# Optimization experiments

Hardware: AMD Instinct MI355X
Metric: run time of the kernel (lower is better)

## Reference

```python
"""One inference step (prompt group + sample group) of a hybrid decoder trunk.

Per layer (Hymba-style parallel head groups, Conformer-style macaron FFNs, adaLN conditioning):
  x = x + 1/2 * gate1(c) * SwiGLU_1(adaLN_1(RMSNorm(x), c))
  x = x + gate2(c) * W_out [ HGRN2 heads | stick-breaking heads ](adaLN_2(RMSNorm(x), c))
  x = x + 1/2 * gate3(c) * SwiGLU_2(adaLN_3(RMSNorm(x), c))
followed by one final adaLN RMSNorm.
Both mixers read columns of ONE combined input projection and write into ONE output projection.

Inputs:
  x_prompt (BATCH, SEQ, D_MODEL), x_sample (DEC_BATCH, DEC_SEQ, D_MODEL)
  cache_k, cache_v (DEPTH, N_PHYS, PAGE_SIZE, N_HEADS_B, HEAD_DIM_B)  paged stick-breaking K/V pool
  state_hgrn (DEPTH, DEC_BATCH, N_HEADS_A, HEAD_DIM_A, HEAD_DIM_A)   HGRN2 recurrent state
  page_table (DEC_BATCH, PAST_LEN // PAGE_SIZE) int32
  c_prompt (BATCH, D_MODEL), c_sample (DEC_BATCH, D_MODEL) conditioning vectors
  weights (leading DEPTH axis for per-layer weights)
Outputs (tuple):
  y_prompt (BATCH, SEQ, D_MODEL)
  y_sample (DEC_BATCH, DEC_SEQ, D_MODEL)
  k_prompt, v_prompt (DEPTH, BATCH, SEQ, N_HEADS_B, HEAD_DIM_B)          new K/V rows (row layout of the pool)
  k_sample, v_sample (DEPTH, DEC_BATCH, DEC_SEQ, N_HEADS_B, HEAD_DIM_B)  new K/V rows
  s_prompt (DEPTH, BATCH, N_HEADS_A, HEAD_DIM_A, HEAD_DIM_A)            HGRN2 state after the prompt
  s_sample (DEPTH, DEC_BATCH, N_HEADS_A, HEAD_DIM_A, HEAD_DIM_A)        HGRN2 state after the new tokens
"""
import jax, jax.numpy as jnp
from jax import lax

D_MODEL = 2048
BATCH = 4
SEQ = 2048
DEPTH = 1
DEC_BATCH = 8
DEC_SEQ = 8
PAST_LEN = 16384
PAGE_SIZE = 128

D_MIX = D_MODEL
D_A = D_MIX // 2
D_B = D_MIX - D_A
HEAD_DIM_A = 128
N_HEADS_A = D_A // HEAD_DIM_A
HEAD_DIM_B = 128
N_HEADS_B = D_B // HEAD_DIM_B
D_IN = 4 * D_A + 3 * D_B
SPLITS = [D_A, 2 * D_A, 3 * D_A, 4 * D_A, 4 * D_A + D_B, 4 * D_A + 2 * D_B]
D_FF = 5632
GLA_CHUNK = 32
Q_BLOCK = 128
N_MOD = 9
SB_BIAS_INIT = -9.0
EPS = 1e-6


def rmsnorm(x, g):
    xf = x.astype(jnp.float32)
    y = xf * lax.rsqrt(jnp.mean(xf * xf, axis=-1, keepdims=True) + EPS)
    return (y * g.astype(jnp.float32)).astype(x.dtype)


def head_rmsnorm(o, g):
    of = o.astype(jnp.float32)
    y = of * lax.rsqrt(jnp.mean(of * of, axis=-1, keepdims=True) + EPS)
    return y.reshape(o.shape[0], o.shape[1], -1) * g.astype(jnp.float32)


def modulate(h, shift, scale):
    return h * (1.0 + scale[:, None, :]) + shift[:, None, :]


def swiglu(h, w_gate, w_up, w_down):
    return (jax.nn.silu(h @ w_gate) * (h @ w_up)) @ w_down


def forget_lower_bounds(lb_logits):
    logits = jnp.concatenate([lb_logits.astype(jnp.float32), jnp.zeros((1, lb_logits.shape[1]), jnp.float32)], axis=0)
    return jnp.cumsum(jax.nn.softmax(logits, axis=0), axis=0)[:lb_logits.shape[0]]


def gated_linear_recurrence(q, k, v, logf, s0, chunk):
    """S_t = diag(f_t) S_{t-1} + k_t v_t^T ; o_t = S_t^T q_t, chunkwise, exact per token.
    q, k, logf (B, T, H, DK); v (B, T, H, DV); s0 (B, H, DK, DV). float32."""
    B, T, H, DK = q.shape
    DV = v.shape[-1]
    n = T // chunk

    def to_chunks(a):
        return a.reshape(B, n, chunk, H, a.shape[-1]).transpose(1, 0, 2, 3, 4)

    causal = jnp.tril(jnp.ones((chunk, chunk), dtype=bool))

    def step(s, xs):
        qi, ki, vi, fi = xs
        b = jnp.cumsum(fi, axis=1)
        b_last = b[:, -1:]
        q_dec = qi * jnp.exp(b)
        k_inv = ki * jnp.exp(-b)
        k_end = ki * jnp.exp(b_last - b)
        a = jnp.einsum('bthk,bshk->bhts', q_dec, k_inv)
        a = jnp.where(causal, a, 0.0)
        o = jnp.einsum('bhts,bshv->bthv', a, vi) + jnp.einsum('bthk,bhkv->bthv', q_dec, s)
        s = jnp.exp(b_last[:, 0])[..., None] * s + jnp.einsum('bshk,bshv->bhkv', k_end, vi)
        return s, o

    s_fin, o = lax.scan(step, s0, (to_chunks(q), to_chunks(k), to_chunks(v), to_chunks(logf)))
    return o.transpose(1, 0, 2, 3, 4).reshape(B, T, H, DV), s_fin


def stick_breaking_block(q, k_segs, v_segs, q_pos, k_pos, bias):
    """q (B, Lq, H, D); key/value segments (B, Lk_i, H, D) in position order; strictly causal.
    A[t,s] = beta[t,s] * prod_{s<j<t} (1 - beta[t,j]), beta = sigmoid(q.k / sqrt(D) + bias_h)."""
    qf = q.astype(jnp.float32) * (HEAD_DIM_B ** -0.5)
    z = jnp.concatenate([jnp.einsum('bqhd,bkhd->bhqk', qf, kk.astype(jnp.float32)) for kk in k_segs], axis=-1)
    z = z + bias.astype(jnp.float32)[None, :, None, None]
    visible = k_pos[None, :] < q_pos[:, None]
    log1mb = jnp.where(visible, jax.nn.log_sigmoid(-z), 0.0)
    rev = lax.cumsum(log1mb, axis=3, reverse=True)
    a = jnp.exp(jnp.where(visible, z + rev, -jnp.inf))
    out = 0.0
    off = 0
    for vv in v_segs:
        L = vv.shape[1]
        out = out + jnp.einsum('bhqk,bkhd->bqhd', a[..., off:off + L], vv.astype(jnp.float32))
        off += L
    return out


def stick_breaking(q, k, v, k_past, v_past, bias):
    Tq = q.shape[1]
    past = 0 if k_past is None else k_past.shape[1]
    pos = jnp.arange(past + Tq, dtype=jnp.int32)
    outs = []
    for start in range(0, Tq, Q_BLOCK):
        end = min(start + Q_BLOCK, Tq)
        k_segs = ([] if k_past is None else [k_past]) + [k[:, :end]]
        v_segs = ([] if v_past is None else [v_past]) + [v[:, :end]]
        outs.append(stick_breaking_block(q[:, start:end], k_segs, v_segs,
                                         pos[past + start:past + end], pos[:past + end], bias))
    return jnp.concatenate(outs, axis=1)


def token_mixer(h, lb, s0, k_past, v_past, chunk, w_in, g_out_a, g_out_b, b_sb, w_out):
    B, T, _ = h.shape
    proj = h @ w_in
    q_a, f_a, i_a, g_a, q_b, k_b, v_b = jnp.split(proj, SPLITS, axis=-1)

    def heads_a(t):
        return t.reshape(B, T, N_HEADS_A, HEAD_DIM_A)

    def heads_b(t):
        return t.reshape(B, T, N_HEADS_B, HEAD_DIM_B)

    f = lb + (1.0 - lb) * jax.nn.sigmoid(f_a.astype(jnp.float32))
    o_a, s_fin = gated_linear_recurrence(
        heads_a(q_a.astype(jnp.float32)) * (HEAD_DIM_A ** -0.5),
        heads_a(1.0 - f), heads_a(i_a.astype(jnp.float32)), heads_a(jnp.log(f)),
        s0.astype(jnp.float32), chunk)
    o_a = head_rmsnorm(o_a, g_out_a).astype(h.dtype) * jax.nn.silu(g_a)

    kh, vh = heads_b(k_b), heads_b(v_b)
    o_b = head_rmsnorm(stick_breaking(heads_b(q_b), kh, vh, k_past, v_past, b_sb), g_out_b).astype(h.dtype)

    out = jnp.concatenate([o_a, o_b], axis=-1) @ w_out
    return out, s_fin.astype(s0.dtype), kh, vh


def decoder_layer(x, c, lb, s0, k_past, v_past, chunk,
                  norm_ffn1, norm_mix, norm_ffn2, w_mod, b_mod,
                  w_ffn1_gate, w_ffn1_up, w_ffn1_down,
                  w_in, g_out_a, g_out_b, b_sb, w_out,
                  w_ffn2_gate, w_ffn2_up, w_ffn2_down):
    mod = jax.nn.silu(c) @ w_mod + b_mod
    sh1, sc1, ga1, sh2, sc2, ga2, sh3, sc3, ga3 = jnp.split(mod, N_MOD, axis=-1)
    h = modulate(rmsnorm(x, norm_ffn1), sh1, sc1)
    x = x + 0.5 * ga1[:, None, :] * swiglu(h, w_ffn1_gate, w_ffn1_up, w_ffn1_down)
    h = modulate(rmsnorm(x, norm_mix), sh2, sc2)
    m, s_fin, k_new, v_new = token_mixer(h, lb, s0, k_past, v_past, chunk, w_in, g_out_a, g_out_b, b_sb, w_out)
    x = x + ga2[:, None, :] * m
    h = modulate(rmsnorm(x, norm_ffn2), sh3, sc3)
    x = x + 0.5 * ga3[:, None, :] * swiglu(h, w_ffn2_gate, w_ffn2_up, w_ffn2_down)
    return x, s_fin, k_new, v_new


def final_norm(x, c, norm_final, w_final_mod, b_final_mod):
    shift, scale = jnp.split(jax.nn.silu(c) @ w_final_mod + b_final_mod, 2, axis=-1)
    return modulate(rmsnorm(x, norm_final), shift, scale)


def setup_inputs(seed: int = 0) -> dict:
    key = jax.random.key(seed)
    it = iter(jax.random.split(key, 40))

    def nrm(shape, std):
        return std * jax.random.normal(next(it), shape, dtype=jnp.float32)

    n_pages = PAST_LEN // PAGE_SIZE
    n_used = DEC_BATCH * n_pages
    n_phys = n_used + max(1, n_used // 4)
    page_table = jax.random.permutation(next(it), n_phys)[:n_used].reshape(DEC_BATCH, n_pages).astype(jnp.int32)
    sd = D_MODEL ** -0.5
    return {
        "x_prompt": nrm((BATCH, SEQ, D_MODEL), 1.0),
        "x_sample": nrm((DEC_BATCH, DEC_SEQ, D_MODEL), 1.0),
        "cache_k": nrm((DEPTH, n_phys, PAGE_SIZE, N_HEADS_B, HEAD_DIM_B), 1.0),
        "cache_v": nrm((DEPTH, n_phys, PAGE_SIZE, N_HEADS_B, HEAD_DIM_B), 1.0),
        "state_hgrn": nrm((DEPTH, DEC_BATCH, N_HEADS_A, HEAD_DIM_A, HEAD_DIM_A), 0.4),
        "page_table": page_table,
        "c_prompt": nrm((BATCH, D_MODEL), 1.0),
        "c_sample": nrm((DEC_BATCH, D_MODEL), 1.0),
        "lb_logits": nrm((DEPTH, D_A), 0.1),
        "norm_ffn1": 1.0 + nrm((DEPTH, D_MODEL), 0.02),
        "norm_mix": 1.0 + nrm((DEPTH, D_MODEL), 0.02),
        "norm_ffn2": 1.0 + nrm((DEPTH, D_MODEL), 0.02),
        "w_mod": nrm((DEPTH, D_MODEL, N_MOD * D_MODEL), 0.5 * sd),
        "b_mod": nrm((DEPTH, N_MOD * D_MODEL), 0.02),
        "w_ffn1_gate": nrm((DEPTH, D_MODEL, D_FF), sd),
        "w_ffn1_up": nrm((DEPTH, D_MODEL, D_FF), sd),
        "w_ffn1_down": nrm((DEPTH, D_FF, D_MODEL), D_FF ** -0.5),
        "w_in": nrm((DEPTH, D_MODEL, D_IN), sd),
        "g_out_a": 1.0 + nrm((DEPTH, D_A), 0.02),
        "g_out_b": 1.0 + nrm((DEPTH, D_B), 0.02),
        "b_sb": SB_BIAS_INIT + nrm((DEPTH, N_HEADS_B), 0.1),
        "w_out": nrm((DEPTH, D_MIX, D_MODEL), D_MIX ** -0.5),
        "w_ffn2_gate": nrm((DEPTH, D_MODEL, D_FF), sd),
        "w_ffn2_up": nrm((DEPTH, D_MODEL, D_FF), sd),
        "w_ffn2_down": nrm((DEPTH, D_FF, D_MODEL), D_FF ** -0.5),
        "norm_final": 1.0 + nrm((D_MODEL,), 0.02),
        "w_final_mod": nrm((D_MODEL, 2 * D_MODEL), 0.5 * sd),
        "b_final_mod": nrm((2 * D_MODEL,), 0.02),
    }


def reference(x_prompt, x_sample, cache_k, cache_v, state_hgrn, page_table, c_prompt, c_sample,
              lb_logits, norm_ffn1, norm_mix, norm_ffn2, w_mod, b_mod,
              w_ffn1_gate, w_ffn1_up, w_ffn1_down, w_in, g_out_a, g_out_b, b_sb, w_out,
              w_ffn2_gate, w_ffn2_up, w_ffn2_down, norm_final, w_final_mod, b_final_mod):
    lbs = forget_lower_bounds(lb_logits)
    xp, xs = x_prompt, x_sample
    n_dec = x_sample.shape[0]
    s0_prompt = jnp.zeros((x_prompt.shape[0], N_HEADS_A, HEAD_DIM_A, HEAD_DIM_A), x_prompt.dtype)
    chunk_prompt = min(GLA_CHUNK, x_prompt.shape[1])
    chunk_sample = x_sample.shape[1]
    kp_l, vp_l, sp_l, ks_l, vs_l, ss_l = [], [], [], [], [], []
    for l in range(DEPTH):
        lw = (norm_ffn1[l], norm_mix[l], norm_ffn2[l], w_mod[l], b_mod[l],
              w_ffn1_gate[l], w_ffn1_up[l], w_ffn1_down[l],
              w_in[l], g_out_a[l], g_out_b[l], b_sb[l], w_out[l],
              w_ffn2_gate[l], w_ffn2_up[l], w_ffn2_down[l])
        xp, sp, kp, vp = decoder_layer(xp, c_prompt, lbs[l], s0_prompt, None, None, chunk_prompt, *lw)
        k_past = jnp.take(cache_k[l], page_table, axis=0).reshape(n_dec, -1, N_HEADS_B, HEAD_DIM_B)
        v_past = jnp.take(cache_v[l], page_table, axis=0).reshape(n_dec, -1, N_HEADS_B, HEAD_DIM_B)
        xs, ss, ks, vs = decoder_layer(xs, c_sample, lbs[l], state_hgrn[l], k_past, v_past, chunk_sample, *lw)
        kp_l.append(kp); vp_l.append(vp); sp_l.append(sp)
        ks_l.append(ks); vs_l.append(vs); ss_l.append(ss)
    y_prompt = final_norm(xp, c_prompt, norm_final, w_final_mod, b_final_mod)
    y_sample = final_norm(xs, c_sample, norm_final, w_final_mod, b_final_mod)
    k_prompt = jnp.stack(kp_l)
    v_prompt = jnp.stack(vp_l)
    k_sample = jnp.stack(ks_l)
    v_sample = jnp.stack(vs_l)
    s_prompt = jnp.stack(sp_l)
    s_sample = jnp.stack(ss_l)
    return (y_prompt, y_sample, k_prompt, v_prompt, k_sample, v_sample, s_prompt, s_sample)
```

## Files before the change

### kernel.hip

```cpp
#include <hip/hip_runtime.h>
#include <cstdio>
#include <cstdint>

constexpr int DM = 2048, SEQ = 2048, NB = 4, MP = NB * SEQ  , DECB = 8, DECT = 8, MS = DECB * DECT  ;
constexpr int MREAL = MP + MS  , MPAD = 8448  ;
constexpr int DFF = 5632, DIN = 7168, NMODC = 9 * DM  , NFMODC = 2 * DM;
constexpr int DA = 1024, NHEAD = 8, HD = 128, PAST = 16384, PAGE = 128, NPAGES = PAST / PAGE  ;
constexpr float EPS = 1e-6f, QSCALE = 0.08838834764831845f  ;
constexpr float LOG2E = 1.4426950408889634f, LN2 = 0.6931471805599453f;
constexpr size_t OFF_YP = 0, OFF_YS = OFF_YP + (size_t)MP * DM, OFF_KP = OFF_YS + (size_t)MS * DM, OFF_VP = OFF_KP + (size_t)MP * DA,
                 OFF_KS = OFF_VP + (size_t)MP * DA, OFF_VS = OFF_KS + (size_t)MS * DA, OFF_SP = OFF_VS + (size_t)MS * DA,
                 OFF_SS = OFF_SP + (size_t)NB * NHEAD * HD * HD, OUT_TOTAL = OFF_SS + (size_t)DECB * NHEAD * HD * HD;
enum { I_XP = 0, I_XS, I_CK, I_CV, I_ST, I_PT, I_CP, I_CS, I_LB, I_N1, I_NM, I_N2, I_WMOD, I_BMOD, I_WG1, I_WU1, I_WD1, I_WIN, I_GOA, I_GOB, I_BSB, I_WOUT,
       I_WG2, I_WU2, I_WD2, I_NF, I_WFM, I_BFM, N_IN };
constexpr size_t MiB = 1u << 20;
constexpr size_t WS_CTL = 0, CTL_BYTES = 1 * MiB;
constexpr size_t WS_MOD = 1 * MiB;
constexpr size_t WS_FMOD = 2 * MiB;
constexpr size_t WS_LBV = 3 * MiB;
constexpr size_t WS_WGU1 = 4 * MiB, WS_WD1 = 48 * MiB, WS_WIN = 70 * MiB, WS_WOUT = 98 * MiB, WS_WGU2 = 106 * MiB, WS_WD2 = 150 * MiB;
constexpr size_t WS_XN = 172 * MiB;
constexpr size_t WS_H = 206 * MiB;
constexpr size_t WS_X = 298 * MiB;
constexpr size_t WS_QA = 364 * MiB, WS_IA = 381 * MiB, WS_GA = 398 * MiB, WS_QB = 415 * MiB, WS_KB = 432 * MiB, WS_VB = 449 * MiB;
constexpr size_t WS_LF = 466 * MiB;
constexpr size_t WS_OM = 500 * MiB;
constexpr size_t WS_PART = 534 * MiB;
constexpr size_t WS_END = 700 * MiB;

#define GAS __attribute__((address_space(1)))
#define LAS __attribute__((address_space(3)))
typedef unsigned short bf16;
typedef unsigned v4u __attribute__((ext_vector_type(4)));
typedef unsigned v2u __attribute__((ext_vector_type(2)));
typedef float f32x4 __attribute__((ext_vector_type(4)));
typedef float f32x2 __attribute__((ext_vector_type(2)));
typedef short bf16x8 __attribute__((ext_vector_type(8)));

struct Args { const void* in[N_IN]; float* out; unsigned char* ws; };

__device__ __forceinline__ unsigned f2bf(float f) { unsigned u = __builtin_bit_cast(unsigned, f); return (u + 0x7fffu + ((u >> 16) & 1u)) >> 16; }
__device__ __forceinline__ unsigned pk2(float lo, float hi) { return f2bf(lo) | (f2bf(hi) << 16); }
__device__ __forceinline__ float bf2f(unsigned short b) { return __builtin_bit_cast(float, (unsigned)b << 16); }
__device__ __forceinline__ float bflo(unsigned w) { return __builtin_bit_cast(float, w << 16); }
__device__ __forceinline__ float bfhi(unsigned w) { return __builtin_bit_cast(float, w & 0xffff0000u); }
__device__ __forceinline__ float sigmoid_f(float x) { return __builtin_amdgcn_rcpf(1.f + __expf(-x)); }
__device__ __forceinline__ float silu_f(float x) { return x * sigmoid_f(x); }
__device__ __forceinline__ int mod_row(int r) { const int s = 4 + ((r - MP) >> 3); return r < MP ? (r >> 11) : (s > 11 ? 11 : s); }
__device__ __forceinline__ float wave_sum(float v) {
#pragma unroll
    for (int o = 1; o < 64; o <<= 1) v += __shfl_xor(v, o);
    return v;
}
__device__ __forceinline__ int tid_opaque() { int t = (int)threadIdx.x; asm volatile("" : "+v"(t)); return t; }
#define LDS_WAIT() asm volatile("s_waitcnt lgkmcnt(0)" ::: "memory")
#define VM_WAIT() asm volatile("s_waitcnt vmcnt(0)" ::: "memory")

namespace pg8 {
#define PG8_LAS __attribute__((address_space(3)))
typedef unsigned short bf16_t;
typedef short bf16x8 __attribute__((ext_vector_type(8)));
typedef float f32x4 __attribute__((ext_vector_type(4)));
typedef unsigned u32x4 __attribute__((ext_vector_type(4)));
constexpr int BM = 256, BK = 64, HALF = 128, HTB = HALF * BK * 2  , STAGE_BYTES = 8 * HTB, NXCD = 8, WGM = 8;

__host__ __device__ __forceinline__ int lds_byte(int r, int c) { const int st = (r >> 4) * 2 + (c >> 5), rr = r & 15, cc = c & 31, ob = rr * 64 + cc * 2; return st * 1024 + (ob ^ (((ob >> 9) & 1) << 5)); }
__host__ __device__ __forceinline__ void stage_rc(int b, int& R, int& C) { const int st = b / 1024, sb = b % 1024, swz = sb ^ (((sb >> 9) & 1) << 5); R = (st >> 1) * 16 + swz / 64; C = (st & 1) * 32 + (swz % 64) / 2; }
__host__ __device__ __forceinline__ int perm32(int rho) { const int n = rho >> 4, i = rho & 15; return 8 * (i >> 2) + 4 * n + (i & 3); }

struct Unit { int pm, pn; };
struct Gemm { const bf16_t* A; const bf16_t* Bt; int M, N, K; };

struct StaticOrder {
    int nM, nN, nwg, G, c;
    __host__ __device__ void init(int M, int N, int G_, int c_) { nM = M / BM; nN = N / BM; nwg = nM * nN; G = G_; c = c_; }
    __host__ __device__ bool next(int i, Unit& u) const {
        const long L = (long)i * G + c; if (L >= nwg) return false;
        int wgid = (int)L; { const int q = nwg / NXCD, r = nwg % NXCD, xcd = wgid % NXCD, off = wgid / NXCD; wgid = (xcd < r ? xcd * (q + 1) : r * (q + 1) + (xcd - r) * q) + off; }
        const int nig = WGM * nN, gid = wgid / nig, fm = gid * WGM, gsz = (nM - fm) < WGM ? (nM - fm) : WGM;
        u.pm = fm + ((wgid % nig) % gsz); u.pn = (wgid % nig) / gsz; return true;
    }
    __device__ __forceinline__ void a_ready(const Unit&) const {}
    __device__ __forceinline__ void done(const Unit&) const {}
};


__device__ __forceinline__ unsigned cvt_pk_bf16(float lo, float hi) { unsigned r; asm volatile("v_cvt_pk_bf16_f32 %0, %1, %2" : "=v"(r) : "v"(lo), "v"(hi)); return r; }

struct EpiSwiGLU {
    static constexpr bool PERM = true, AFTER_DRAIN = false;
    bf16_t* H; int ldh;
    __device__ __forceinline__ void operator()(const f32x4 (&acc)[2][2][4][2], const Unit& u, int wr, int wc, int fr, int fq) const {
        const int row0 = u.pm * BM + wr * 64 + fr, col0 = u.pn * HALF + wc * 32 + 8 * fq;
#pragma unroll
        for (int ai = 0; ai < 2; ++ai)
#pragma unroll
            for (int m = 0; m < 4; ++m) {
                const f32x4 g0 = acc[ai][0][m][0], g1 = acc[ai][0][m][1], u0 = acc[ai][1][m][0], u1 = acc[ai][1][m][1];
                float v[8];
#pragma unroll
                for (int j = 0; j < 4; ++j) { v[j] = silu_f(g0[j]) * u0[j]; v[4 + j] = silu_f(g1[j]) * u1[j]; }
                u32x4 w; w.x = cvt_pk_bf16(v[0], v[1]); w.y = cvt_pk_bf16(v[2], v[3]); w.z = cvt_pk_bf16(v[4], v[5]); w.w = cvt_pk_bf16(v[6], v[7]);
                *(u32x4*)(H + (size_t)(row0 + ai * HALF + m * 16) * ldh + col0) = w;
            }
    }
};
struct EpiResid {
    static constexpr bool PERM = false, AFTER_DRAIN = false;
    const float* xp; const float* xs; float* X; const float* gate; float scale;
    __device__ __forceinline__ void operator()(const f32x4 (&acc)[2][2][4][2], const Unit& u, int wr, int wc, int fr, int fq) const {
        const int col0 = u.pn * BM + wc * 32 + 4 * fq;
#pragma unroll
        for (int ai = 0; ai < 2; ++ai)
#pragma unroll
            for (int m = 0; m < 4; ++m) {
                const int row = u.pm * BM + ai * HALF + wr * 64 + m * 16 + fr;
                if (row < MREAL) {
                    const float* base = xp ? (row < MP ? xp + (size_t)row * DM : xs + (size_t)(row - MP) * DM) : X + (size_t)row * DM;
                    const float* gr = gate + (size_t)mod_row(row) * NMODC;
#pragma unroll
                    for (int bj = 0; bj < 2; ++bj)
#pragma unroll
                        for (int n = 0; n < 2; ++n) { const int c = col0 + bj * HALF + n * 16;
                            const f32x4 gv = *(const f32x4*)(gr + c), bv = *(const f32x4*)(base + c);
                            *(f32x4*)(X + (size_t)row * DM + c) = bv + (gv * scale) * acc[ai][bj][m][n]; }
                }
            }
    }
};
struct EpiProj {
    static constexpr bool PERM = true, AFTER_DRAIN = false;
    unsigned char* ws; float* LF; float* out; const float* lbv;
    template <int MODE> __device__ __forceinline__ void run(const f32x4 (&acc)[2][2][4][2], const Unit& u, int wr, int wc, int fr, int fq, bf16_t* B, float s, size_t offp, size_t offs) const {
        const int cb = (u.pn & 3) * BM + wc * 32 + 8 * fq;
#pragma unroll
        for (int ai = 0; ai < 2; ++ai)
#pragma unroll
            for (int m = 0; m < 4; ++m) {
                const int row = u.pm * BM + ai * HALF + wr * 64 + m * 16 + fr;
#pragma unroll
                for (int bj = 0; bj < 2; ++bj) {
                    const int c = cb + bj * HALF; const size_t o = (size_t)row * DA + c;
                    f32x4 v0 = acc[ai][bj][m][0], v1 = acc[ai][bj][m][1];
                    if constexpr (MODE == 1) {
                        const f32x4 l0 = *(const f32x4*)(lbv + c), l1 = *(const f32x4*)(lbv + c + 4);
#pragma unroll
                        for (int j = 0; j < 4; ++j) { v0[j] = __builtin_amdgcn_logf(l0[j] + (1.f - l0[j]) * sigmoid_f(v0[j])); v1[j] = __builtin_amdgcn_logf(l1[j] + (1.f - l1[j]) * sigmoid_f(v1[j])); }
                        *(f32x4*)(LF + o) = v0; *(f32x4*)(LF + o + 4) = v1;
                    } else {
                        if constexpr (MODE == 3) {
                            if (row < MREAL) { float* dst = row < MP ? out + offp + o : out + offs + (o - (size_t)MP * DA); *(f32x4*)dst = v0; *(f32x4*)(dst + 4) = v1; }
                        }
                        if constexpr (MODE == 0) { v0 = v0 * s; v1 = v1 * s; }
                        if constexpr (MODE == 2) {
#pragma unroll
                            for (int j = 0; j < 4; ++j) { v0[j] = silu_f(v0[j]); v1[j] = silu_f(v1[j]); }
                        }
                        u32x4 w; w.x = cvt_pk_bf16(v0[0], v0[1]); w.y = cvt_pk_bf16(v0[2], v0[3]); w.z = cvt_pk_bf16(v1[0], v1[1]); w.w = cvt_pk_bf16(v1[2], v1[3]);
                        *(u32x4*)(B + o) = w;
                    }
                }
            }
    }
    __device__ __forceinline__ void operator()(const f32x4 (&acc)[2][2][4][2], const Unit& u, int wr, int wc, int fr, int fq) const {
        const int rng = u.pn >> 2;
        bf16_t* B = (bf16_t*)(ws + WS_QA + (size_t)(rng == 0 ? 0 : rng - 1) * (WS_IA - WS_QA));
        if (rng == 1) run<1>(acc, u, wr, wc, fr, fq, nullptr, 1.f, 0, 0);
        else if (rng == 3) run<2>(acc, u, wr, wc, fr, fq, B, 1.f, 0, 0);
        else if (rng >= 5) run<3>(acc, u, wr, wc, fr, fq, B, 1.f, rng == 5 ? OFF_KP : OFF_VP, rng == 5 ? OFF_KS : OFF_VS);
        else run<0>(acc, u, wr, wc, fr, fq, B, rng == 2 ? 1.f : (rng == 4 ? QSCALE * LOG2E : QSCALE), 0, 0);
    }
};
template <class Epi, class Sched, bool ALIGN_EPI = false, bool SP2 = false>
__device__ __forceinline__ void gemm_phase(PG8_LAS unsigned char* lds, const Gemm g, const Sched& S, const Epi& E) {
    const int tid = tid_opaque(), wid = __builtin_amdgcn_readfirstlane(tid >> 6), lane = tid & 63, wr = wid >> 2, wc = wid & 3, fr = lane & 15, fq = lane >> 4;
    const int K = g.K, nt = K / BK;
    unsigned voffA[2], voffB[2];
#pragma unroll
    for (int i = 0; i < 2; ++i) { int R, C; stage_rc(tid * 16 + i * 8192, R, C); const int Rb = Epi::PERM ? ((R & ~31) + perm32(R & 31)) : R;
        voffA[i] = (unsigned)(R * K + C) * 2u; voffB[i] = (unsigned)(Rb * K + C) * 2u; }
    const size_t kstep = (size_t)(BK * 2);
    const size_t hstep = (size_t)HALF * K * 2;
    const size_t tstep = 2 * hstep;
    const unsigned ldsw = (unsigned)wid * 1024u;
    const int aoff = lds_byte(wr * 64 + fr, fq * 8), boff = lds_byte(wc * 32 + fr, fq * 8);
#define PG8_SA(b, h) (((b) * 2 + (h)) * HTB)
#define PG8_SB(b, h) ((4 + (b) * 2 + (h)) * HTB)
#define PG8_STAGE(bufoff, gbase, voff) do { _Pragma("unroll") for (int _i = 0; _i < 2; ++_i) \
        __builtin_amdgcn_global_load_lds((const unsigned*)((const char*)(gbase) + (voff)[_i]), (PG8_LAS unsigned*)(lds + (bufoff) + ldsw + _i * 8192), 16, 0, 0); } while (0)
#define PG8_LDA(dst, b, h) do { _Pragma("unroll") for (int m = 0; m < 4; ++m) _Pragma("unroll") for (int k = 0; k < 2; ++k) dst[m][k] = *(const PG8_LAS bf16x8*)(lds + PG8_SA(b, h) + aoff + m * 2048 + k * 1024); } while (0)
#define PG8_LDB(dst, b, h) do { _Pragma("unroll") for (int n = 0; n < 2; ++n) _Pragma("unroll") for (int k = 0; k < 2; ++k) dst[n][k] = *(const PG8_LAS bf16x8*)(lds + PG8_SB(b, h) + boff + n * 2048 + k * 1024); } while (0)
#define PG8_MMA(ai, bj, At, Bt) do { __builtin_amdgcn_s_setprio(1); _Pragma("unroll") for (int m = 0; m < 4; ++m) _Pragma("unroll") for (int n = 0; n < 2; ++n) _Pragma("unroll") for (int k = 0; k < 2; ++k) \
        acc[ai][bj][m][n] = __builtin_amdgcn_mfma_f32_16x16x32_bf16(Bt[n][k], At[m][k], acc[ai][bj][m][n], 0, 0, 0); __builtin_amdgcn_s_setprio(0); } while (0)
#define PG8_WAIT_V(n) asm volatile("s_waitcnt vmcnt(" #n ")" ::: "memory")
#define PG8_WAIT_L(n) asm volatile("s_waitcnt lgkmcnt(" #n ")" ::: "memory")
#define PG8_BAR __builtin_amdgcn_s_barrier()
#define PG8_SCHED __builtin_amdgcn_sched_barrier(0)
    Unit cur, nxt; int ui = 0;
    if (!S.next(0, cur)) return;
    f32x4 acc[2][2][4][2];
#pragma unroll
    for (int a = 0; a < 2; ++a)
#pragma unroll
        for (int b = 0; b < 2; ++b)
#pragma unroll
            for (int m = 0; m < 4; ++m)
#pragma unroll
                for (int n = 0; n < 2; ++n) acc[a][b][m][n] = (f32x4){0.f, 0.f, 0.f, 0.f};
    bf16x8 At[4][2], B0[2][2], B1[2][2];
    const char* cA = (const char*)g.A + (size_t)cur.pm * tstep; const char* cB = (const char*)g.Bt + (size_t)cur.pn * tstep;
    S.a_ready(cur);
    if constexpr (SP2) {
        PG8_STAGE(PG8_SB(0, 0), cB, voffB); PG8_STAGE(PG8_SB(0, 1), cB + hstep, voffB); PG8_STAGE(PG8_SA(0, 0), cA, voffA); PG8_STAGE(PG8_SA(0, 1), cA + hstep, voffA);
        if (wr == 1) PG8_BAR;
        PG8_WAIT_V(2); PG8_BAR;
        PG8_STAGE(PG8_SB(1, 0), cB + kstep, voffB); PG8_STAGE(PG8_SA(1, 0), cA + kstep, voffA); PG8_STAGE(PG8_SB(1, 1), cB + hstep + kstep, voffB);
        PG8_WAIT_V(6); PG8_BAR;
    } else {
        PG8_STAGE(PG8_SB(0, 0), cB, voffB); PG8_STAGE(PG8_SA(0, 0), cA, voffA); PG8_STAGE(PG8_SB(0, 1), cB + hstep, voffB); PG8_STAGE(PG8_SA(0, 1), cA + hstep, voffA);
        if (wr == 1) PG8_BAR;
        PG8_WAIT_V(4); PG8_BAR;
        PG8_STAGE(PG8_SB(1, 0), cB + kstep, voffB); PG8_STAGE(PG8_SA(1, 0), cA + kstep, voffA); PG8_STAGE(PG8_SB(1, 1), cB + hstep + kstep, voffB);
        PG8_WAIT_V(6); PG8_BAR;
    }
    for (;;) {
        const bool has_next = S.next(ui + 1, nxt);
        const char* nA = has_next ? (const char*)g.A + (size_t)nxt.pm * tstep : cA; const char* nB = has_next ? (const char*)g.Bt + (size_t)nxt.pn * tstep : cB;
        for (int t = 0; t < nt; t += 2) {
            const bool last = (t == nt - 2);
            const char* a1 = cA + (size_t)(t + 1) * kstep;
            const char* a2 = last ? nA : cA + (size_t)(t + 2) * kstep; const char* b2 = last ? nB : cB + (size_t)(t + 2) * kstep;
            const char* a3 = a2 + kstep; const char* b3 = b2 + kstep;
            if (last && has_next) S.a_ready(nxt);
            if constexpr (SP2) {
            PG8_LDB(B0, 0, 0); PG8_LDB(B1, 0, 1); PG8_SCHED; PG8_LDA(At, 0, 0); PG8_STAGE(PG8_SA(1, 1), a1 + hstep, voffA);
            PG8_WAIT_V(8); PG8_WAIT_L(0); PG8_BAR; PG8_MMA(0, 0, At, B0); PG8_MMA(0, 1, At, B1); PG8_BAR; PG8_SCHED;
            PG8_LDA(At, 0, 1); PG8_STAGE(PG8_SB(0, 0), b2, voffB); PG8_STAGE(PG8_SB(0, 1), b2 + hstep, voffB); PG8_STAGE(PG8_SA(0, 0), a2, voffA);
            PG8_WAIT_V(8); PG8_WAIT_L(0); PG8_BAR; PG8_MMA(1, 0, At, B0); PG8_MMA(1, 1, At, B1); PG8_BAR; PG8_SCHED;
            PG8_LDB(B0, 1, 0); PG8_LDB(B1, 1, 1); PG8_SCHED; PG8_LDA(At, 1, 0); PG8_STAGE(PG8_SA(0, 1), a2 + hstep, voffA);
            PG8_WAIT_V(8); PG8_WAIT_L(0); PG8_BAR; PG8_MMA(0, 0, At, B0); PG8_MMA(0, 1, At, B1); PG8_BAR; PG8_SCHED;
            PG8_LDA(At, 1, 1); PG8_STAGE(PG8_SB(1, 0), b3, voffB); PG8_STAGE(PG8_SB(1, 1), b3 + hstep, voffB); PG8_STAGE(PG8_SA(1, 0), a3, voffA);
            PG8_WAIT_V(8); PG8_WAIT_L(0); PG8_BAR; PG8_MMA(1, 0, At, B0); PG8_MMA(1, 1, At, B1); PG8_BAR; PG8_SCHED;
            } else {
            PG8_LDB(B0, 0, 0); PG8_SCHED; PG8_LDA(At, 0, 0); PG8_STAGE(PG8_SA(1, 1), a1 + hstep, voffA);
            PG8_WAIT_L(8); PG8_BAR; PG8_WAIT_L(0); PG8_MMA(0, 0, At, B0); PG8_BAR; PG8_SCHED;
            PG8_LDB(B1, 0, 1); PG8_STAGE(PG8_SB(0, 0), b2, voffB);
            PG8_BAR; PG8_WAIT_L(0); PG8_MMA(0, 1, At, B1); PG8_BAR;
            PG8_LDA(At, 0, 1); PG8_STAGE(PG8_SA(0, 0), a2, voffA);
            PG8_BAR; PG8_WAIT_L(0); PG8_MMA(1, 0, At, B0); PG8_BAR; PG8_SCHED;
            PG8_STAGE(PG8_SB(0, 1), b2 + hstep, voffB);
            PG8_WAIT_V(6); PG8_BAR; PG8_MMA(1, 1, At, B1); PG8_BAR;
            PG8_LDB(B0, 1, 0); PG8_SCHED; PG8_LDA(At, 1, 0); PG8_STAGE(PG8_SA(0, 1), a2 + hstep, voffA);
            PG8_WAIT_L(8); PG8_BAR; PG8_WAIT_L(0); PG8_MMA(0, 0, At, B0); PG8_BAR; PG8_SCHED;
            PG8_LDB(B1, 1, 1); PG8_STAGE(PG8_SB(1, 0), b3, voffB);
            PG8_BAR; PG8_WAIT_L(0); PG8_MMA(0, 1, At, B1); PG8_BAR;
            PG8_LDA(At, 1, 1); PG8_STAGE(PG8_SA(1, 0), a3, voffA);
            PG8_BAR; PG8_WAIT_L(0); PG8_MMA(1, 0, At, B0); PG8_BAR; PG8_SCHED;
            PG8_STAGE(PG8_SB(1, 1), b3 + hstep, voffB);
            PG8_WAIT_V(6); PG8_BAR; PG8_MMA(1, 1, At, B1); PG8_BAR;
            }
        }
        if constexpr (ALIGN_EPI) { if (wr == 0) PG8_BAR; }
        if constexpr (!Epi::AFTER_DRAIN) { E(acc, cur, wr, wc, fr, fq); S.done(cur); }
        if (!has_next) break;
#pragma unroll
        for (int a = 0; a < 2; ++a)
#pragma unroll
            for (int b = 0; b < 2; ++b)
#pragma unroll
                for (int m = 0; m < 4; ++m)
#pragma unroll
                    for (int n = 0; n < 2; ++n) acc[a][b][m][n] = (f32x4){0.f, 0.f, 0.f, 0.f};
        cur = nxt; cA = nA; cB = nB; ++ui;
        if constexpr (ALIGN_EPI) { if (wr == 1) PG8_BAR; }
    }
    PG8_WAIT_V(0);
    if constexpr (!ALIGN_EPI) { if (wr == 0) PG8_BAR; }
    PG8_BAR;
    if constexpr (Epi::AFTER_DRAIN) { E.fused(acc, cur, wr, wc, fr, fq, lds, wid, lane); S.done(cur); }
#undef PG8_SA
#undef PG8_SB
#undef PG8_STAGE
#undef PG8_LDA
#undef PG8_LDB
#undef PG8_MMA
#undef PG8_WAIT_V
#undef PG8_WAIT_L
#undef PG8_BAR
#undef PG8_SCHED
}
}

constexpr int NTHR = 512, NWAVES = 8;
constexpr int LDS_BYTES = 155648;

#define IN_F(i) ((const float*)a.in[i])
#define WS_F(off) ((float*)(a.ws + (off)))
#define WS_B(off) ((bf16*)(a.ws + (off)))

__device__ __forceinline__ void phase_mod(const Args& a, LAS unsigned char* lds, int bid, int nblk) {
    const int tid = tid_opaque(), lane = tid & 63, w = tid >> 6;
    LAS float* sc = (LAS float*)lds;
    LAS float* red = (LAS float*)(lds + 98304);
    for (int i = tid; i < 12 * DM; i += NTHR) { const int b = i >> 11, k = i & 2047; const float c = b < 4 ? IN_F(I_CP)[b * DM + k] : IN_F(I_CS)[(b - 4) * DM + k]; sc[i] = silu_f(c); }
    if (bid == 0) for (int i = tid; i < DA; i += NTHR) WS_F(WS_LBV)[i] = sigmoid_f(IN_F(I_LB)[i]);
    __syncthreads();
    for (int u = bid; u < 176; u += nblk) {
        const bool fm = u >= 144; const int n0 = (fm ? u - 144 : u) * 128, ld = fm ? NFMODC : NMODC;
        const float* W = fm ? IN_F(I_WFM) : IN_F(I_WMOD); const float* bias = fm ? IN_F(I_BFM) : IN_F(I_BMOD); float* outp = fm ? WS_F(WS_FMOD) : WS_F(WS_MOD);
        f32x2 acc[12];
#pragma unroll
        for (int b = 0; b < 12; ++b) acc[b] = (f32x2){0.f, 0.f};
        const float* wp = W + (size_t)(w * 256) * ld + n0 + 2 * lane;
        for (int k = 0; k < 256; k += 4) {
            const f32x2 w0 = *(const f32x2*)(wp + (size_t)(k + 0) * ld), w1 = *(const f32x2*)(wp + (size_t)(k + 1) * ld), w2 = *(const f32x2*)(wp + (size_t)(k + 2) * ld), w3 = *(const f32x2*)(wp + (size_t)(k + 3) * ld);
#pragma unroll
            for (int b = 0; b < 12; ++b) { const f32x4 s = *(const LAS f32x4*)(sc + b * DM + w * 256 + k); acc[b] += w0 * s.x + w1 * s.y + w2 * s.z + w3 * s.w; }
        }
#pragma unroll
        for (int b = 0; b < 12; ++b) *(LAS f32x2*)(red + (w * 12 + b) * 128 + 2 * lane) = acc[b];
        __syncthreads();
        for (int i = tid; i < 12 * 128; i += NTHR) { const int b = i >> 7, c = i & 127; float s = 0.f;
#pragma unroll
            for (int ww = 0; ww < 8; ++ww) s += red[(ww * 12 + b) * 128 + c];
            outp[(size_t)b * ld + n0 + c] = s + bias[n0 + c]; }
        __syncthreads();
    }
}

__device__ __forceinline__ void cvt_item(const float* W, int K, int N, bf16* WT, int k0, int n0, int drow0, LAS float* scr, int lane) {
#pragma unroll 8
    for (int i = 0; i < 32; ++i) { const int kk = 2 * i + (lane >> 5); scr[kk * 33 + (lane & 31)] = W[(size_t)(k0 + kk) * N + n0 + (lane & 31)]; }
    LDS_WAIT(); asm volatile("" ::: "memory");
    const int c = lane & 7;
#pragma unroll
    for (int j = 0; j < 4; ++j) { const int n = (lane >> 3) + 8 * j; const LAS float* s = scr + (8 * c) * 33 + n;
        v4u o; o.x = pk2(s[0 * 33], s[1 * 33]); o.y = pk2(s[2 * 33], s[3 * 33]); o.z = pk2(s[4 * 33], s[5 * 33]); o.w = pk2(s[6 * 33], s[7 * 33]);
        *(GAS v4u*)(WT + (size_t)(drow0 + n) * K + k0 + 8 * c) = o; }
    LDS_WAIT(); asm volatile("" ::: "memory");
}
__device__ __forceinline__ void cvt_matrix(const float* W, int K, int N, bf16* WT, int mode, LAS float* scr, int gw, int ngw, int lane) {
    const int nblk = N / 32, nitems = (K / 64) * nblk;
    for (int it = gw; it < nitems; it += ngw) { const int kb = it / nblk, nb = it % nblk, n0 = 32 * nb;
        const int drow0 = mode == 0 ? n0 : ((n0 >> 7) * 256 + (mode == 2 ? 128 : 0) + (n0 & 127));
        cvt_item(W, K, N, WT, 64 * kb, n0, drow0, scr, lane); }
}
__device__ __forceinline__ void phase_cvt(const Args& a, LAS unsigned char* lds, int bid, int nblk, int first, int last) {
    const int tid = tid_opaque(), lane = tid & 63, w = tid >> 6;
    LAS float* scr = (LAS float*)(lds + w * 16384);
    const int gw = bid * NWAVES + w, ngw = nblk * NWAVES;
    if (first <= 0 && 0 <= last) { cvt_matrix(IN_F(I_WG1), DM, DFF, WS_B(WS_WGU1), 1, scr, gw, ngw, lane); cvt_matrix(IN_F(I_WU1), DM, DFF, WS_B(WS_WGU1), 2, scr, gw, ngw, lane);
                                   cvt_matrix(IN_F(I_WD1), DFF, DM, WS_B(WS_WD1), 0, scr, gw, ngw, lane); }
    if (first <= 1 && 1 <= last) { cvt_matrix(IN_F(I_WIN), DM, DIN, WS_B(WS_WIN), 0, scr, gw, ngw, lane); cvt_matrix(IN_F(I_WOUT), DM, DM, WS_B(WS_WOUT), 0, scr, gw, ngw, lane); }
    if (first <= 2 && 2 <= last) { cvt_matrix(IN_F(I_WG2), DM, DFF, WS_B(WS_WGU2), 1, scr, gw, ngw, lane); cvt_matrix(IN_F(I_WU2), DM, DFF, WS_B(WS_WGU2), 2, scr, gw, ngw, lane);
                                   cvt_matrix(IN_F(I_WD2), DFF, DM, WS_B(WS_WD2), 0, scr, gw, ngw, lane); }
}

template <bool FINAL>
__device__ __forceinline__ void phase_norm(const Args& a, int bid, int nblk, bool from_inputs, const float* gvec, const float* modp, int ldmod, int sh_off, int sc_off) {
    const int tid = tid_opaque(), lane = tid & 63, w = tid >> 6;
    const int gw = bid * NWAVES + w, ngw = nblk * NWAVES;
    const int nrows = MREAL;
    for (int r = gw; r < nrows; r += ngw) {
        if (r >= MREAL) {
            GAS v4u* o = (GAS v4u*)(WS_B(WS_XN) + (size_t)r * DM) + lane;
#pragma unroll
            for (int j = 0; j < 4; ++j) o[64 * j] = (v4u){0u, 0u, 0u, 0u};
            continue;
        }
        const float* xrow = from_inputs ? (r < MP ? IN_F(I_XP) + (size_t)r * DM : IN_F(I_XS) + (size_t)(r - MP) * DM) : WS_F(WS_X) + (size_t)r * DM;
        const GAS f32x4* xr = (const GAS f32x4*)xrow + lane;
        f32x4 v[8]; float s = 0.f;
#pragma unroll
        for (int j = 0; j < 8; ++j) { v[j] = xr[64 * j]; s += (v[j].x * v[j].x + v[j].y * v[j].y) + (v[j].z * v[j].z + v[j].w * v[j].w); }
        const float rstd = 1.0f / sqrtf(wave_sum(s) * (1.f / DM) + EPS);
        const float* mr = modp + (size_t)mod_row(r) * ldmod;
#pragma unroll
        for (int j = 0; j < 8; ++j) {
            const int c = 4 * (lane + 64 * j);
            const f32x4 g = *(const f32x4*)(gvec + c), sh = *(const f32x4*)(mr + sh_off + c), sc = *(const f32x4*)(mr + sc_off + c);
            const f32x4 y = (v[j] * rstd * g) * (1.f + sc) + sh;
            if (FINAL) { float* dst = r < MP ? a.out + OFF_YP + (size_t)r * DM : a.out + OFF_YS + (size_t)(r - MP) * DM; *(f32x4*)(dst + c) = y; }
            else { v2u o; o.x = pk2(y.x, y.y); o.y = pk2(y.z, y.w); *(GAS v2u*)(WS_B(WS_XN) + (size_t)r * DM + c) = o; }
        }
    }
}

__device__ __forceinline__ void hgrn_unit(const Args& a, LAS unsigned char* lds, int unit) {
    const int tid = tid_opaque(), dv = tid & 127, g = tid >> 7;
    const bool smp = unit >= 32; const int u = smp ? unit - 32 : unit, b = u >> 3, h = u & 7;
    const int T = smp ? DECT : SEQ, row0 = smp ? MP + b * DECT : b * SEQ;
    float* sout = a.out + (smp ? OFF_SS : OFF_SP) + (size_t)u * HD * HD;
    LAS float* fL = (LAS float*)lds; LAS float* kL = fL + 2048; LAS float* qL = kL + 2048; LAS float* vL = qL + 2048; LAS float* red = vL + 2048;
    const bf16* QA = WS_B(WS_QA); const bf16* IA = WS_B(WS_IA); const bf16* GA = WS_B(WS_GA); const float* LF = WS_F(WS_LF);
    float S[32];
#pragma unroll
    for (int i = 0; i < 32; ++i) S[i] = smp ? IN_F(I_ST)[(size_t)u * HD * HD + (size_t)(32 * g + i) * HD + dv] : 0.f;
    for (int t0 = 0; t0 < T; t0 += 16) {
        const int nt = (T - t0) < 16 ? (T - t0) : 16;
        for (int i = tid; i < nt * 128; i += NTHR) { const int tt = i >> 7, ch = i & 127; const size_t o = (size_t)(row0 + t0 + tt) * DA + h * HD + ch;
            const float f = __builtin_amdgcn_exp2f(LF[o]);   fL[i] = f; kL[i] = 1.f - f; qL[i] = bf2f(QA[o]); vL[i] = bf2f(IA[o]); }
        __syncthreads();
        for (int tt = 0; tt < nt; ++tt) {
            const float v = vL[tt * 128 + dv]; float op = 0.f;
#pragma unroll
            for (int i4 = 0; i4 < 8; ++i4) {
                const f32x4 f4 = *(const LAS f32x4*)(fL + tt * 128 + g * 32 + 4 * i4), k4 = *(const LAS f32x4*)(kL + tt * 128 + g * 32 + 4 * i4), q4 = *(const LAS f32x4*)(qL + tt * 128 + g * 32 + 4 * i4);
#pragma unroll
                for (int j = 0; j < 4; ++j) { S[4 * i4 + j] = f4[j] * S[4 * i4 + j] + k4[j] * v; op += S[4 * i4 + j] * q4[j]; }
            }
            red[(g * 16 + tt) * 128 + dv] = op;
        }
        __syncthreads();
        { const int tt = tid >> 5, l32 = tid & 31;
          if (tt < nt) {
            f32x4 o = (f32x4){0.f, 0.f, 0.f, 0.f};
#pragma unroll
            for (int gg = 0; gg < 4; ++gg) o += *(const LAS f32x4*)(red + (gg * 16 + tt) * 128 + 4 * l32);
            float ss = (o.x * o.x + o.y * o.y) + (o.z * o.z + o.w * o.w);
#pragma unroll
            for (int m = 1; m < 32; m <<= 1) ss += __shfl_xor(ss, m);
            const float rstd = 1.0f / sqrtf(ss * (1.f / HD) + EPS);
            const int row = row0 + t0 + tt, col = h * HD + 4 * l32;
            const f32x4 gw = *(const f32x4*)(IN_F(I_GOA) + col); const v2u gt = *(const v2u*)(GA + (size_t)row * DA + col);
            v2u w; w.x = pk2(o.x * rstd * gw.x * bflo(gt.x), o.y * rstd * gw.y * bfhi(gt.x)); w.y = pk2(o.z * rstd * gw.z * bflo(gt.y), o.w * rstd * gw.w * bfhi(gt.y));
            *(v2u*)(WS_B(WS_OM) + (size_t)row * DM + col) = w;
          } }
        __syncthreads();
    }
#pragma unroll
    for (int i = 0; i < 32; ++i) sout[(size_t)(32 * g + i) * HD + dv] = S[i];
}

__device__ __forceinline__ void sb_tile(const LAS float* Kt, const LAS float* Vt, const LAS float* q, float bias, int lane, int nvis  , float& R, float& o0, float& o1) {
    float z = bias;
#pragma unroll 8
    for (int d = 0; d < HD; d += 4) { const f32x4 qv = *(const LAS f32x4*)(q + d);
        z += qv.x * Kt[lane * 129 + d] + qv.y * Kt[lane * 129 + d + 1] + qv.z * Kt[lane * 129 + d + 2] + qv.w * Kt[lane * 129 + d + 3]; }
    const bool vis = lane < nvis;
    const float L = vis ? -(z > 20.f ? z : log1pf(__expf(z))) : 0.f;
    float c = L;
#pragma unroll
    for (int off = 1; off < 64; off <<= 1) { const float t = __shfl_down(c, off); if (lane + off < 64) c += t; }
    const float P = vis ? __expf(z + c + R) : 0.f;
    R += __shfl(c, 0);
#pragma unroll 8
    for (int s = 0; s < 64; ++s) { const float p = __builtin_bit_cast(float, __builtin_amdgcn_readlane(__builtin_bit_cast(int, P), s));
        o0 += p * Vt[s * 128 + lane]; o1 += p * Vt[s * 128 + 64 + lane]; }
}
__device__ __forceinline__ void sb_finish(const Args& a, int row, int h, int lane, float o0, float o1) {
    const float ss = wave_sum(o0 * o0 + o1 * o1);
    const float rstd = 1.0f / sqrtf(ss * (1.f / HD) + EPS);
    const float* gw = IN_F(I_GOB) + h * HD; bf16* dst = WS_B(WS_OM) + (size_t)row * DM + DA + h * HD;
    dst[lane] = (bf16)f2bf(o0 * rstd * gw[lane]); dst[64 + lane] = (bf16)f2bf(o1 * rstd * gw[64 + lane]);
}
__device__ __forceinline__ void sb_stage_bf16(const Args& a, LAS float* Kt, LAS float* Vt, int krow0, int nvalid, int h, int tid) {
    const bf16* KB = WS_B(WS_KB); const bf16* VB = WS_B(WS_VB);
#pragma unroll
    for (int i = 0; i < 2; ++i) { const int ch = tid + i * NTHR, r = ch >> 4, d0 = (ch & 15) * 8;
        v4u kv = (v4u){0u, 0u, 0u, 0u}, vv = (v4u){0u, 0u, 0u, 0u};
        if (r < nvalid) { const size_t o = (size_t)(krow0 + r) * DA + h * HD + d0; kv = *(const v4u*)(KB + o); vv = *(const v4u*)(VB + o); }
        LAS float* kd = Kt + r * 129 + d0; LAS float* vd = Vt + r * 128 + d0;
        kd[0] = bflo(kv.x); kd[1] = bfhi(kv.x); kd[2] = bflo(kv.y); kd[3] = bfhi(kv.y); kd[4] = bflo(kv.z); kd[5] = bfhi(kv.z); kd[6] = bflo(kv.w); kd[7] = bfhi(kv.w);
        vd[0] = bflo(vv.x); vd[1] = bfhi(vv.x); vd[2] = bflo(vv.y); vd[3] = bfhi(vv.y); vd[4] = bflo(vv.z); vd[5] = bfhi(vv.z); vd[6] = bflo(vv.w); vd[7] = bfhi(vv.w); }
}
__device__ __forceinline__ void sb_unit_prompt(const Args& a, LAS unsigned char* lds, int unit) {
    const int tid = tid_opaque(), lane = tid & 63, w = tid >> 6;
    const int bh = unit >> 8, qb = unit & 255, b = bh >> 3, h = bh & 7, t = qb * 8 + w, row = b * SEQ + t;
    LAS float* Kt = (LAS float*)lds; LAS float* Vt = Kt + 64 * 129; LAS float* qs = Vt + 64 * 128;
    if (lane < 32) { const v2u qv = *(const v2u*)(WS_B(WS_QB) + (size_t)row * DA + h * HD + 4 * lane); LAS float* q = qs + w * HD + 4 * lane; q[0] = bflo(qv.x) * LN2; q[1] = bfhi(qv.x) * LN2; q[2] = bflo(qv.y) * LN2; q[3] = bfhi(qv.y) * LN2; }
    const float bias = IN_F(I_BSB)[h];
    float R = 0.f, o0 = 0.f, o1 = 0.f;
    for (int j = (qb * 8 + 6) >> 6; j >= 0; --j) {
        __syncthreads();
        sb_stage_bf16(a, Kt, Vt, b * SEQ + 64 * j, 64, h, tid);
        __syncthreads();
        int nvis = t - 64 * j; nvis = nvis < 0 ? 0 : (nvis > 64 ? 64 : nvis);
        sb_tile(Kt, Vt, qs + w * HD, bias, lane, nvis, R, o0, o1);
    }
    sb_finish(a, row, h, lane, o0, o1);
    __syncthreads();
}
__device__ __forceinline__ void sb_unit_sample(const Args& a, LAS unsigned char* lds, int unit) {
    const int tid = tid_opaque(), lane = tid & 63, w = tid >> 6;
    const int b = unit >> 3, h = unit & 7, row = MP + b * DECT + w;
    LAS float* Kt = (LAS float*)lds; LAS float* Vt = Kt + 64 * 129; LAS float* qs = Vt + 64 * 128;
    if (lane < 32) { const v2u qv = *(const v2u*)(WS_B(WS_QB) + (size_t)row * DA + h * HD + 4 * lane); LAS float* q = qs + w * HD + 4 * lane; q[0] = bflo(qv.x) * LN2; q[1] = bfhi(qv.x) * LN2; q[2] = bflo(qv.y) * LN2; q[3] = bfhi(qv.y) * LN2; }
    const float bias = IN_F(I_BSB)[h];
    float R = 0.f, o0 = 0.f, o1 = 0.f;
    __syncthreads();
    sb_stage_bf16(a, Kt, Vt, MP + b * DECT, DECT, h, tid);
    __syncthreads();
    sb_tile(Kt, Vt, qs + w * HD, bias, lane, w, R, o0, o1);
    const int* pt = (const int*)a.in[I_PT] + b * NPAGES;
    for (int j = PAST / 64 - 1; j >= 0; --j) {
        __syncthreads();
        { const int page = pt[j >> 1]; const size_t base = ((size_t)page * PAGE + (j & 1) * 64) * (NHEAD * HD) + h * HD;
          const float* ck = IN_F(I_CK) + base; const float* cv = IN_F(I_CV) + base;
#pragma unroll
          for (int i = 0; i < 4; ++i) { const int ch = tid + i * NTHR, r = ch >> 5, d0 = (ch & 31) * 4;
              const f32x4 kv = *(const f32x4*)(ck + (size_t)r * (NHEAD * HD) + d0), vv = *(const f32x4*)(cv + (size_t)r * (NHEAD * HD) + d0);
              LAS float* kd = Kt + r * 129 + d0; kd[0] = kv.x; kd[1] = kv.y; kd[2] = kv.z; kd[3] = kv.w;
              *(LAS f32x4*)(Vt + r * 128 + d0) = vv; } }
        __syncthreads();
        sb_tile(Kt, Vt, qs + w * HD, bias, lane, 64, R, o0, o1);
    }
    sb_finish(a, row, h, lane, o0, o1);
    __syncthreads();
}

typedef float f32x16 __attribute__((ext_vector_type(16)));
typedef short s16x4 __attribute__((ext_vector_type(4)));
typedef short v4i16_t __attribute__((ext_vector_type(4)));
typedef __bf16 bf16x2_t __attribute__((ext_vector_type(2)));
#define MFMA32(a, b, c) __builtin_amdgcn_mfma_f32_32x32x16_bf16((a), (b), (c), 0, 0, 0)

__device__ __forceinline__ unsigned cvtpk(float lo, float hi) { f32x2 v = {lo, hi}; bf16x2_t b = __builtin_convertvector(v, bf16x2_t); return __builtin_bit_cast(unsigned, b); }
template <int S> __device__ __forceinline__ bf16x8 pack8(const f32x16& x) {
    v4u p; p.x = cvtpk(x[8 * S + 0], x[8 * S + 1]); p.y = cvtpk(x[8 * S + 2], x[8 * S + 3]); p.z = cvtpk(x[8 * S + 4], x[8 * S + 5]); p.w = cvtpk(x[8 * S + 6], x[8 * S + 7]);
    return __builtin_bit_cast(bf16x8, p);
}
__device__ __forceinline__ unsigned off_a(unsigned row, unsigned ch) { return 2048u * (row >> 3) + 512u * (ch >> 2) + 64u * (row & 7) + 16u * ((ch & 3) ^ ((row >> 2) & 3)); }
__device__ __forceinline__ s16x4 vtr(const LAS unsigned char* p) { return __builtin_bit_cast(s16x4, __builtin_amdgcn_ds_read_tr16_b64_v4i16((LAS v4i16_t*)p)); }


template <bool DUAL, class Epi>
__device__ __forceinline__ void sgemm64_unit(const bf16* A, int K, const bf16* B0, const bf16* B1, LAS unsigned char* lds, const Epi& E) {
    const int tid = tid_opaque(), lane = tid & 63, w = tid >> 6, r = lane & 31, hh = lane >> 5;
    const int kw = K >> 3, k0 = w * kw, steps = kw >> 4;
    const bf16* pa0 = A + (size_t)r * K + k0 + 8 * hh; const bf16* pa1 = pa0 + (size_t)32 * K;
    const bf16* pb0 = B0 + (size_t)r * K + k0 + 8 * hh; const bf16* pb1 = B1 + (size_t)r * K + k0 + 8 * hh;
    f32x16 c00, c10, c01, c11;
#pragma unroll
    for (int i = 0; i < 16; ++i) { c00[i] = 0.f; c10[i] = 0.f; c01[i] = 0.f; c11[i] = 0.f; }
#pragma unroll 4
    for (int s = 0; s < steps; ++s) {
        const bf16x8 a0 = *(const bf16x8*)(pa0 + 16 * s), a1 = *(const bf16x8*)(pa1 + 16 * s), b0 = *(const bf16x8*)(pb0 + 16 * s);
        c00 = MFMA32(a0, b0, c00); c10 = MFMA32(a1, b0, c10);
        if constexpr (DUAL) { const bf16x8 b1 = *(const bf16x8*)(pb1 + 16 * s); c01 = MFMA32(a0, b1, c01); c11 = MFMA32(a1, b1, c11); }
    }
    constexpr int NT = DUAL ? 4 : 2;
    LAS float* red = (LAS float*)lds;
    __syncthreads();
#pragma unroll
    for (int i = 0; i < 16; ++i) { red[((w * NT + 0) * 16 + i) * 64 + lane] = c00[i]; red[((w * NT + 1) * 16 + i) * 64 + lane] = c10[i];
        if constexpr (DUAL) { red[((w * NT + 2) * 16 + i) * 64 + lane] = c01[i]; red[((w * NT + 3) * 16 + i) * 64 + lane] = c11[i]; } }
    __syncthreads();
#pragma unroll
    for (int j = 0; j < 4; ++j) { const int idx = tid + NTHR * j, mt = idx >> 10, reg = (idx >> 6) & 15, ln = idx & 63;
        float v0 = 0.f, v1 = 0.f;
#pragma unroll
        for (int ww = 0; ww < 8; ++ww) { v0 += red[((ww * NT + mt) * 16 + reg) * 64 + ln]; if constexpr (DUAL) v1 += red[((ww * NT + 2 + mt) * 16 + reg) * 64 + ln]; }
        E(32 * mt + (reg & 3) + 8 * (reg >> 2) + 4 * (ln >> 5), ln & 31, v0, v1); }
}
__device__ __forceinline__ void proj_store_sample(unsigned char* ws, float* out, int sr, int c, float v) {
    const int rng = c >> 10, cc = c & 1023; const size_t o = (size_t)(MP + sr) * DA + cc;
    if (rng == 1) { const float l = ((const float*)(ws + WS_LBV))[cc]; ((float*)(ws + WS_LF))[o] = __builtin_amdgcn_logf(l + (1.f - l) * sigmoid_f(v)); return; }
    if (rng == 5) out[OFF_KS + (size_t)sr * DA + cc] = v;
    if (rng == 6) out[OFF_VS + (size_t)sr * DA + cc] = v;
    if (rng == 0) v *= QSCALE; if (rng == 4) v *= QSCALE * LOG2E; if (rng == 3) v = silu_f(v);
    bf16* B = (bf16*)(ws + WS_QA + (size_t)(rng == 0 ? 0 : rng - 1) * (WS_IA - WS_QA));
    B[o] = (bf16)f2bf(v);
}
struct SEpiSwiGLU { bf16* H; int col0; __device__ __forceinline__ void operator()(int row, int col, float g, float u) const { H[(size_t)(MP + row) * DFF + col0 + col] = (bf16)f2bf(silu_f(g) * u); } };
struct SEpiResid { const float* base  ; float* X; const float* gate; float scale; int col0;
    __device__ __forceinline__ void operator()(int row, int col, float v, float) const { const int c = col0 + col;
        X[(size_t)(MP + row) * DM + c] = base[(size_t)row * DM + c] + scale * gate[(size_t)(4 + (row >> 3)) * NMODC + c] * v; } };
struct SEpiProj { unsigned char* ws; float* out; int col0; __device__ __forceinline__ void operator()(int row, int col, float v, float) const { proj_store_sample(ws, out, row, col0 + col, v); } };

template <int WHICH> __device__ __forceinline__ void phase_gemm(const Args& a, LAS unsigned char* lds, int bid, int nblk) {
    using namespace pg8;
    if constexpr (WHICH == 1 || WHICH == 5) {
        const bf16* W = WS_B(WHICH == 1 ? WS_WGU1 : WS_WGU2);
        Gemm g{WS_B(WS_XN), W, MP, 2 * DFF, DM}; StaticOrder S; S.init(MP, 2 * DFF, nblk, bid);
        EpiSwiGLU E{WS_B(WS_H), DFF};
        gemm_phase<EpiSwiGLU, StaticOrder, true, true>(lds, g, S, E);
        for (int j = bid - nblk / 2; j >= 0 && j < DFF / 32; j += nblk / 2) { const int n0 = 32 * j, wrow = (n0 >> 7) * 256 + (n0 & 127);
            SEpiSwiGLU SE{WS_B(WS_H), n0};
            sgemm64_unit<true>(WS_B(WS_XN) + (size_t)MP * DM, DM, W + (size_t)wrow * DM, W + (size_t)(wrow + 128) * DM, lds, SE); }
    } else if constexpr (WHICH == 2 || WHICH == 6) {
        const bf16* W = WS_B(WHICH == 2 ? WS_WD1 : WS_WD2);
        Gemm g{WS_B(WS_H), W, MP, DM, DFF}; StaticOrder S; S.init(MP, DM, nblk, bid);
        EpiResid E{WHICH == 2 ? IN_F(I_XP) : nullptr, IN_F(I_XS), WS_F(WS_X), WS_F(WS_MOD) + (WHICH == 2 ? 2 : 8) * DM, 0.5f};
        gemm_phase<EpiResid, StaticOrder, true, true>(lds, g, S, E);
        for (int j = bid; j < DM / 32; j += nblk) {
            SEpiResid SE{WHICH == 2 ? IN_F(I_XS) : WS_F(WS_X) + (size_t)MP * DM, WS_F(WS_X), WS_F(WS_MOD) + (WHICH == 2 ? 2 : 8) * DM, 0.5f, 32 * j};
            sgemm64_unit<false>(WS_B(WS_H) + (size_t)MP * DFF, DFF, W + (size_t)(32 * j) * DFF, W, lds, SE); }
    } else if constexpr (WHICH == 3) {
        Gemm g{WS_B(WS_XN), WS_B(WS_WIN), MP, DIN, DM}; StaticOrder S; S.init(MP, DIN, nblk, bid);
        EpiProj E{a.ws, WS_F(WS_LF), a.out, WS_F(WS_LBV)};
        gemm_phase<EpiProj, StaticOrder, true, true>(lds, g, S, E);
        for (int j = bid - nblk / 2; j >= 0 && j < DIN / 32; j += nblk / 2) {
            SEpiProj SE{a.ws, a.out, 32 * j};
            sgemm64_unit<false>(WS_B(WS_XN) + (size_t)MP * DM, DM, WS_B(WS_WIN) + (size_t)(32 * j) * DM, WS_B(WS_WIN), lds, SE); }
    } else {
        Gemm g{WS_B(WS_OM), WS_B(WS_WOUT), MP, DM, DM}; StaticOrder S; S.init(MP, DM, nblk, bid);
        EpiResid E{nullptr, IN_F(I_XS), WS_F(WS_X), WS_F(WS_MOD) + 5 * DM, 1.0f};
        gemm_phase<EpiResid, StaticOrder, true, true>(lds, g, S, E);
        for (int j = bid; j < DM / 32; j += nblk) {
            SEpiResid SE{WS_F(WS_X) + (size_t)MP * DM, WS_F(WS_X), WS_F(WS_MOD) + 5 * DM, 1.0f, 32 * j};
            sgemm64_unit<false>(WS_B(WS_OM) + (size_t)MP * DM, DM, WS_B(WS_WOUT) + (size_t)(32 * j) * DM, WS_B(WS_WOUT), lds, SE); }
    }
}

constexpr size_t WS_QD = WS_PART + 48 * MiB, WS_KI = WS_QD + 17 * MiB, WS_DEC = WS_KI + 17 * MiB;
static_assert(WS_DEC + 2 * MiB <= 700 * MiB, "workspace map");
__device__ __forceinline__ void phase_hprep(const Args& a, int bid, int nblk) {
    const int tid = tid_opaque(), lane = tid & 63, w = tid >> 6;
    const float* LF = WS_F(WS_LF); const bf16* QA = WS_B(WS_QA);
    for (int item = bid * NWAVES + w; item < NB * NHEAD * (SEQ / 32); item += nblk * NWAVES) {
        const int u = item >> 6, c = item & 63, b = u >> 3, h = u & 7;
        const size_t g0 = (size_t)(b * SEQ + 32 * c) * DA + h * HD + 2 * lane;
        f32x2 bc = (f32x2){0.f, 0.f};
#pragma unroll 8
        for (int t = 0; t < 32; ++t) {
            const size_t o = g0 + (size_t)t * DA;
            const f32x2 l = *(const f32x2*)(LF + o); const unsigned q = *(const unsigned*)(QA + o);
            bc += l;
            const float k0 = 1.f - __builtin_amdgcn_exp2f(l.x), k1 = 1.f - __builtin_amdgcn_exp2f(l.y);
            const float e0 = __builtin_amdgcn_exp2f(bc.x), e1 = __builtin_amdgcn_exp2f(bc.y);
            const float n0 = __builtin_amdgcn_exp2f(-bc.x), n1 = __builtin_amdgcn_exp2f(-bc.y);
            *(unsigned*)(WS_B(WS_QD) + o) = cvtpk(bflo(q) * e0, bfhi(q) * e1);
            *(unsigned*)(WS_B(WS_KI) + o) = cvtpk(k0 * n0, k1 * n1);
        }
        const f32x2 tot = bc;
        *(f32x2*)(WS_F(WS_DEC) + ((size_t)u * 64 + c) * HD + 2 * lane) = (f32x2){__builtin_amdgcn_exp2f(tot.x), __builtin_amdgcn_exp2f(tot.y)};
    }
}

constexpr int HG_BUF = 25600, HG_QD = 0, HG_KI = 8192, HG_VV = 16384, HG_DEC = 24576, HG_SSX = 2 * HG_BUF;

__device__ __forceinline__ void hgrn_chain_prompt(const Args& a, LAS unsigned char* lds, int u) {
    const int tid = tid_opaque(), lane = tid & 63, w = __builtin_amdgcn_readfirstlane(tid >> 6);
    const int b = u >> 3, h = u & 7, row00 = b * SEQ;
    const bf16* IA = WS_B(WS_IA); const bf16* GA = WS_B(WS_GA);
    constexpr int NCH = SEQ / 32;
    if (w >= 4) {
        const int pt = tid - 256;
        const bf16* QD = WS_B(WS_QD); const bf16* KI = WS_B(WS_KI); const float* DEC = WS_F(WS_DEC) + (size_t)u * 64 * HD;
        const int row0 = pt >> 4, ch = pt & 15;
        const size_t gsrc = (size_t)(row00 + row0) * DA + h * HD + 8 * ch;
        const unsigned ld0 = off_a(row0, ch), ld1 = off_a(row0 + 16, ch);
        v4u rA[6], rB[6]; float dA = 0.f, dB = 0.f;
#define HG_LOAD(R, D, cc) do { const size_t o_ = gsrc + (size_t)(cc) * 32 * DA; R[0] = *(const v4u*)(QD + o_); R[1] = *(const v4u*)(QD + o_ + 16 * DA); R[2] = *(const v4u*)(KI + o_); R[3] = *(const v4u*)(KI + o_ + 16 * DA); \
            R[4] = *(const v4u*)(IA + o_); R[5] = *(const v4u*)(IA + o_ + 16 * DA); if (pt < 128) D = DEC[(size_t)(cc) * HD + pt]; } while (0)
#define HG_WRITE(R, D, cc) do { LAS unsigned char* b_ = lds + ((cc) & 1) * HG_BUF; *(LAS v4u*)(b_ + HG_QD + ld0) = R[0]; *(LAS v4u*)(b_ + HG_QD + ld1) = R[1]; *(LAS v4u*)(b_ + HG_KI + ld0) = R[2]; *(LAS v4u*)(b_ + HG_KI + ld1) = R[3]; \
            *(LAS v4u*)(b_ + HG_VV + ld0) = R[4]; *(LAS v4u*)(b_ + HG_VV + ld1) = R[5]; if (pt < 128) *(LAS float*)(b_ + HG_DEC + 4 * pt) = D; } while (0)
        HG_LOAD(rA, dA, 0); HG_LOAD(rB, dB, 1);
        for (int c = 0; c < NCH; c += 2) {
            HG_WRITE(rA, dA, c); if (c + 2 < NCH) HG_LOAD(rA, dA, c + 2);
            __syncthreads();
            HG_WRITE(rB, dB, c + 1); if (c + 3 < NCH) HG_LOAD(rB, dB, c + 3);
            __syncthreads();
        }
#undef HG_LOAD
#undef HG_WRITE
        __syncthreads();
    } else {
        const int r = lane & 31, hh = lane >> 5, q4 = (lane & 15) >> 2, p4 = lane & 3, blk = (lane >> 4) & 1;
        int pb[4];
#pragma unroll
        for (int x = 0; x < 4; ++x) pb[x] = (int)(2048u * (r >> 3) + 64u * (r & 7) + 16u * ((unsigned)x ^ ((r >> 2) & 3)) + 8u * hh);
        const int vp0 = (int)(64u * (4 * hh + q4) + 16u * ((2 * blk + (p4 >> 1)) ^ ((0u + hh) & 3)) + 8u * (p4 & 1));
        const int vp1 = (int)(2048u + 64u * (4 * hh + q4) + 16u * ((2 * blk + (p4 >> 1)) ^ ((2u + hh) & 3)) + 8u * (p4 & 1));
        const int nb0 = (int)(2048u * hh + 64u * q4 + 16u * ((2 * blk + (p4 >> 1)) ^ ((2u * hh) & 3)) + 8u * (p4 & 1));
        const int nb1 = (int)(2048u * hh + 64u * (4 + q4) + 16u * ((2 * blk + (p4 >> 1)) ^ ((2u * hh + 1) & 3)) + 8u * (p4 & 1));
        const int tm = r - 4 * hh;
        f32x16 S[4];
#pragma unroll
        for (int kt = 0; kt < 4; ++kt)
#pragma unroll
            for (int i = 0; i < 16; ++i) S[kt][i] = 0.f;
        f32x16 oprev;
#pragma unroll
        for (int i = 0; i < 16; ++i) oprev[i] = 0.f;
        const float* gwv = IN_F(I_GOA) + h * HD + 32 * w;
        __syncthreads();
        for (int c = 0; c < NCH; ++c) {
            const LAS unsigned char* buf = lds + (c & 1) * HG_BUF;
            if (c > 0) {
                const LAS float* sx = (const LAS float*)(lds + HG_SSX) + ((c - 1) & 1) * 128 + r;
                const float ss = (sx[0] + sx[32]) + (sx[64] + sx[96]);
                const float rstd = 1.0f / sqrtf(ss * (1.f / HD) + EPS);
                const size_t row = (size_t)(row00 + 32 * (c - 1) + r);
#pragma unroll
                for (int g = 0; g < 4; ++g) { const int dv = 32 * w + 8 * g + 4 * hh; const f32x4 gv = *(const f32x4*)(gwv + 8 * g + 4 * hh);
                    const v2u gt = *(const v2u*)(GA + row * DA + h * HD + dv);
                    v2u o2; o2.x = cvtpk(oprev[4 * g] * rstd * gv.x * bflo(gt.x), oprev[4 * g + 1] * rstd * gv.y * bfhi(gt.x));
                    o2.y = cvtpk(oprev[4 * g + 2] * rstd * gv.z * bflo(gt.y), oprev[4 * g + 3] * rstd * gv.w * bfhi(gt.y));
                    *(v2u*)(WS_B(WS_OM) + row * DM + h * HD + dv) = o2; }
            }
            bf16x8 qd[8];
#pragma unroll
            for (int ks = 0; ks < 8; ++ks) { const v2u lo = *(const LAS v2u*)(buf + HG_QD + pb[2 * (ks & 1)] + 512 * (ks >> 1)), hi = *(const LAS v2u*)(buf + HG_QD + pb[2 * (ks & 1) + 1] + 512 * (ks >> 1));
                qd[ks] = __builtin_bit_cast(bf16x8, (v4u){lo.x, lo.y, hi.x, hi.y}); }
            f32x16 at;
#pragma unroll
            for (int i = 0; i < 16; ++i) at[i] = 0.f;
#pragma unroll
            for (int ks = 0; ks < 8; ++ks) { const v2u lo = *(const LAS v2u*)(buf + HG_KI + pb[2 * (ks & 1)] + 512 * (ks >> 1)), hi = *(const LAS v2u*)(buf + HG_KI + pb[2 * (ks & 1) + 1] + 512 * (ks >> 1));
                at = MFMA32(__builtin_bit_cast(bf16x8, (v4u){lo.x, lo.y, hi.x, hi.y}), qd[ks], at); }
            f32x16 o;
#pragma unroll
            for (int i = 0; i < 16; ++i) o[i] = 0.f;
#pragma unroll
            for (int kt = 0; kt < 4; ++kt) { o = MFMA32(pack8<0>(S[kt]), qd[2 * kt], o); o = MFMA32(pack8<1>(S[kt]), qd[2 * kt + 1], o); }
#pragma unroll
            for (int i = 0; i < 16; ++i) at[i] = ((i & 3) + 8 * (i >> 2) <= tm) ? at[i] : 0.f;
            { const bf16x8 p0 = pack8<0>(at), p1 = pack8<1>(at);
              const LAS unsigned char* vv = buf + HG_VV + 512 * w;
              { const s16x4 lo = vtr(vv + vp0), hi = vtr(vv + vp1); o = MFMA32(__builtin_shufflevector(lo, hi, 0, 1, 2, 3, 4, 5, 6, 7), p0, o); }
              { const s16x4 lo = vtr(vv + vp0 + 4096), hi = vtr(vv + vp1 + 4096); o = MFMA32(__builtin_shufflevector(lo, hi, 0, 1, 2, 3, 4, 5, 6, 7), p1, o); } }
            { const LAS unsigned char* vv = buf + HG_VV + 512 * w;
              const s16x4 a0 = vtr(vv + nb0), a1 = vtr(vv + nb1), a2 = vtr(vv + nb0 + 4096), a3 = vtr(vv + nb1 + 4096);
              const bf16x8 vf0 = __builtin_shufflevector(a0, a1, 0, 1, 2, 3, 4, 5, 6, 7), vf1 = __builtin_shufflevector(a2, a3, 0, 1, 2, 3, 4, 5, 6, 7);
#pragma unroll
              for (int kt = 0; kt < 4; ++kt) {
                  const LAS unsigned char* ki = buf + HG_KI + 512 * kt;
                  const s16x4 k0 = vtr(ki + nb0), k1 = vtr(ki + nb1), k2 = vtr(ki + nb0 + 4096), k3 = vtr(ki + nb1 + 4096);
                  S[kt] = MFMA32(__builtin_shufflevector(k0, k1, 0, 1, 2, 3, 4, 5, 6, 7), vf0, S[kt]);
                  S[kt] = MFMA32(__builtin_shufflevector(k2, k3, 0, 1, 2, 3, 4, 5, 6, 7), vf1, S[kt]);
#pragma unroll
                  for (int g = 0; g < 4; ++g) { const f32x4 dc = *(const LAS f32x4*)(buf + HG_DEC + 4 * (32 * kt + 8 * g + 4 * hh));
                      S[kt][4 * g] *= dc.x; S[kt][4 * g + 1] *= dc.y; S[kt][4 * g + 2] *= dc.z; S[kt][4 * g + 3] *= dc.w; }
              } }
            { float ss = 0.f;
#pragma unroll
              for (int i = 0; i < 16; ++i) ss += o[i] * o[i];
              ss += __shfl_xor(ss, 32);
              if (hh == 0) ((LAS float*)(lds + HG_SSX))[(c & 1) * 128 + w * 32 + r] = ss; }
            oprev = o;
            __syncthreads();
        }
        {
            const LAS float* sx = (const LAS float*)(lds + HG_SSX) + ((NCH - 1) & 1) * 128 + r;
            const float ss = (sx[0] + sx[32]) + (sx[64] + sx[96]);
            const float rstd = 1.0f / sqrtf(ss * (1.f / HD) + EPS);
            const size_t row = (size_t)(row00 + 32 * (NCH - 1) + r);
#pragma unroll
            for (int g = 0; g < 4; ++g) { const int dv = 32 * w + 8 * g + 4 * hh; const f32x4 gv = *(const f32x4*)(gwv + 8 * g + 4 * hh);
                const v2u gt = *(const v2u*)(GA + row * DA + h * HD + dv);
                v2u o2; o2.x = cvtpk(oprev[4 * g] * rstd * gv.x * bflo(gt.x), oprev[4 * g + 1] * rstd * gv.y * bfhi(gt.x));
                o2.y = cvtpk(oprev[4 * g + 2] * rstd * gv.z * bflo(gt.y), oprev[4 * g + 3] * rstd * gv.w * bfhi(gt.y));
                *(v2u*)(WS_B(WS_OM) + row * DM + h * HD + dv) = o2; }
        }
        float* sout = a.out + OFF_SP + (size_t)u * HD * HD;
#pragma unroll
        for (int kt = 0; kt < 4; ++kt)
#pragma unroll
            for (int i = 0; i < 16; ++i) sout[(size_t)(32 * kt + (i & 3) + 8 * (i >> 2) + 4 * hh) * HD + 32 * w + r] = S[kt][i];
    }
}
struct SbLane {
    int kb0, kb1;
    int vb0, vb1;
    bf16x8 nu0, nu1;
};
__device__ __forceinline__ SbLane sb_lane_init(int lane) {
    SbLane L; const unsigned r = lane & 31, h = lane >> 5, q = (lane & 15) >> 2, p = lane & 3, blk = (lane >> 4) & 1;
    L.kb0 = (int)(2048u * (r >> 3) + 64u * (r & 7) + 16u * ((0u + h) ^ ((r >> 2) & 3)));
    L.kb1 = (int)(2048u * (r >> 3) + 64u * (r & 7) + 16u * ((2u + h) ^ ((r >> 2) & 3)));
    L.vb0 = (int)(64u * (4 * h + q) + 16u * ((2 * blk + (p >> 1)) ^ ((0u + h) & 3)) + 8u * (p & 1));
    L.vb1 = (int)(2048u + 64u * (4 * h + q) + 16u * ((2 * blk + (p >> 1)) ^ ((2u + h) & 3)) + 8u * (p & 1));
#pragma unroll
    for (int j = 0; j < 8; ++j) { const unsigned k0 = 8 * (j >> 2) + 4 * h + (j & 3), k1 = 16 + k0;
        L.nu0[j] = (k0 >= r) ? (short)0xBF80 : (short)0; L.nu1[j] = (k1 >= r) ? (short)0xBF80 : (short)0; }
    return L;
}
__device__ __forceinline__ void sbm_step(const LAS unsigned char* kt, const LAS unsigned char* vt, const LAS unsigned char* qfl  , int qstride, float bias2, const SbLane& L, f32x16 (&o)[4], float& R, int lane, int tq) {
    f32x16 zt;
#pragma unroll
    for (int r = 0; r < 16; ++r) zt[r] = bias2;
#pragma unroll
    for (int s = 0; s < 8; ++s) { const bf16x8 kf = *(const LAS bf16x8*)(kt + ((s & 1) ? L.kb1 : L.kb0) + 512 * (s >> 1)); const bf16x8 qf = *(const LAS bf16x8*)(qfl + qstride * s); zt = MFMA32(kf, qf, zt); }
    f32x16 sp, cin;
#pragma unroll
    for (int r = 0; r < 16; ++r) {
        const float e = __builtin_amdgcn_exp2f(zt[r]); float l = __builtin_amdgcn_logf(1.f + e); l = zt[r] > 30.f ? zt[r] : l;
        l = ((r & 3) + 8 * (r >> 2) < tq) ? l : 0.f;
        sp[r] = l; cin[r] = zt[r] + R;
    }
    f32x16 out = MFMA32(L.nu0, pack8<0>(sp), cin);
    out = MFMA32(L.nu1, pack8<1>(sp), out);
    const float rn = out[0] - zt[0];
    R = __shfl(rn, lane & 31);
    f32x16 p;
#pragma unroll
    for (int r = 0; r < 16; ++r) { float v = __builtin_amdgcn_exp2f(out[r]); v = ((r & 3) + 8 * (r >> 2) < tq) ? v : 0.f; p[r] = v; }
    const bf16x8 p0 = pack8<0>(p), p1 = pack8<1>(p);
#pragma unroll
    for (int c = 0; c < 4; ++c) {
        { const s16x4 lo = vtr(vt + L.vb0 + 512 * c), hi = vtr(vt + L.vb1 + 512 * c); const bf16x8 vf = __builtin_shufflevector(lo, hi, 0, 1, 2, 3, 4, 5, 6, 7); o[c] = MFMA32(vf, p0, o[c]); }
        { const s16x4 lo = vtr(vt + L.vb0 + 4096 + 512 * c), hi = vtr(vt + L.vb1 + 4096 + 512 * c); const bf16x8 vf = __builtin_shufflevector(lo, hi, 0, 1, 2, 3, 4, 5, 6, 7); o[c] = MFMA32(vf, p1, o[c]); }
    }
}
__device__ __forceinline__ void sbm_finish(const Args& a, const f32x16 (&o)[4], int row, int h, int lane) {
    float ss = 0.f;
#pragma unroll
    for (int c = 0; c < 4; ++c)
#pragma unroll
        for (int r = 0; r < 16; ++r) ss += o[c][r] * o[c][r];
    ss += __shfl_xor(ss, 32);
    const float rstd = 1.0f / sqrtf(ss * (1.f / HD) + EPS);
    const int hh = lane >> 5; const float* gw = IN_F(I_GOB) + h * HD; bf16* dst = WS_B(WS_OM) + (size_t)row * DM + DA + h * HD;
#pragma unroll
    for (int c = 0; c < 4; ++c)
#pragma unroll
        for (int g = 0; g < 4; ++g) { const int d = 32 * c + 8 * g + 4 * hh; const f32x4 gv = *(const f32x4*)(gw + d);
            v2u w; w.x = cvtpk(o[c][4 * g + 0] * rstd * gv.x, o[c][4 * g + 1] * rstd * gv.y); w.y = cvtpk(o[c][4 * g + 2] * rstd * gv.z, o[c][4 * g + 3] * rstd * gv.w);
            *(v2u*)(dst + d) = w; }
}
__device__ __forceinline__ void sbm_unit_prompt(const Args& a, LAS unsigned char* lds, int bh, int qb) {
    const int tid = tid_opaque(), lane = tid & 63, w = __builtin_amdgcn_readfirstlane(tid >> 6);
    const int b = bh >> 3, h = bh & 7, q0 = 256 * qb + 32 * w, idiag = 8 * qb + w;
    const SbLane L = sb_lane_init(lane);
    const bf16* QB = WS_B(WS_QB); const bf16* KB = WS_B(WS_KB); const bf16* VB = WS_B(WS_VB);
    LAS unsigned char* qfl = lds + 65536 + w * 8192 + lane * 16;
    { const bf16* qp = QB + (size_t)(b * SEQ + q0 + (lane & 31)) * DA + h * HD + 8 * (lane >> 5);
#pragma unroll
      for (int s = 0; s < 8; ++s) *(LAS bf16x8*)(qfl + 1024 * s) = *(const bf16x8*)(qp + 16 * s); }
    const float bias2 = IN_F(I_BSB)[h] * LOG2E;
    f32x16 o[4];
#pragma unroll
    for (int c = 0; c < 4; ++c)
#pragma unroll
        for (int r = 0; r < 16; ++r) o[c][r] = 0.f;
    float R = 0.f; const int tq = (lane & 31) - 4 * (lane >> 5);
    const int key0 = tid >> 4, ch = tid & 15;
    const size_t gsrc = (size_t)(b * SEQ + key0) * DA + h * HD + 8 * ch;
    const unsigned ldst = off_a(key0 & 31, ch);
    v4u kr[2], vr[2];
    int j = 4 * qb + 3;
#define SBM_LOAD(jj) do { const size_t o_ = gsrc + (size_t)(jj) * 64 * DA; kr[0] = *(const v4u*)(KB + o_); vr[0] = *(const v4u*)(VB + o_); kr[1] = *(const v4u*)(KB + o_ + 32 * DA); vr[1] = *(const v4u*)(VB + o_ + 32 * DA); } while (0)
#define SBM_WRITE(buf) do { LAS unsigned char* b_ = lds + (buf) * 32768; *(LAS v4u*)(b_ + ldst) = kr[0]; *(LAS v4u*)(b_ + 8192 + ldst) = kr[1]; *(LAS v4u*)(b_ + 16384 + ldst) = vr[0]; *(LAS v4u*)(b_ + 16384 + 8192 + ldst) = vr[1]; } while (0)
    SBM_LOAD(j); SBM_WRITE(0);
    __syncthreads();
    int cur = 0;
    for (; j >= 0; --j) {
        if (j > 0) SBM_LOAD(j - 1);
        const LAS unsigned char* kb_ = lds + cur * 32768; const LAS unsigned char* vb_ = kb_ + 16384;
#pragma unroll 1
        for (int tt = 1; tt >= 0; --tt) { const int ti = 2 * j + tt;
            if (ti <= idiag) sbm_step(kb_ + tt * 8192, vb_ + tt * 8192, qfl, 1024, bias2, L, o, R, lane, ti == idiag ? tq : 64); }
        if (j > 0) SBM_WRITE(cur ^ 1);
        __syncthreads();
        cur ^= 1;
    }
#undef SBM_LOAD
#undef SBM_WRITE
    sbm_finish(a, o, b * SEQ + q0 + (lane & 31), h, lane);
}


constexpr int SEGK = 256, NSEG = PAST / SEGK, PART_STRIDE = 132;
__device__ __forceinline__ void sbm_unit_sample(const Args& a, LAS unsigned char* lds, int b, int seg) {
    const int tid = tid_opaque(), lane = tid & 63, w = __builtin_amdgcn_readfirstlane(tid >> 6);
    const SbLane L = sb_lane_init(lane);
    LAS unsigned char* kimg = lds + w * 16384; LAS unsigned char* vimg = kimg + 8192;
    LAS unsigned char* qreg = lds + 131072 + w * 2048;
    LAS unsigned char* zchunk = lds + 131072 + 16384 + w * 16;
    const int r = lane & 31, hh = lane >> 5;
    if (r < 8) { const bf16* qp = WS_B(WS_QB) + (size_t)(MP + b * DECT + r) * DA + w * HD + 8 * hh;
#pragma unroll
        for (int s = 0; s < 8; ++s) *(LAS bf16x8*)(qreg + (s * 16 + hh * 8 + r) * 16) = *(const bf16x8*)(qp + 16 * s); }
    if (lane == 0) { unsigned z_ = 0u; asm volatile("" : "+v"(z_)); *(LAS v4u*)zchunk = (v4u){z_, z_, z_, z_}; }
    const LAS unsigned char* qfl = r < 8 ? qreg + (hh * 8 + r) * 16 : zchunk; const int qstride = r < 8 ? 256 : 0;
    const float bias2 = IN_F(I_BSB)[w] * LOG2E;
    f32x16 o[4];
#pragma unroll
    for (int c = 0; c < 4; ++c)
#pragma unroll
        for (int q = 0; q < 16; ++q) o[c][q] = 0.f;
    float R = 0.f;
    LDS_WAIT();
    if (seg == NSEG - 1) {
        { const int j = lane >> 3, c2 = (lane & 7) * 2; const size_t src = (size_t)(MP + b * DECT + j) * DA + w * HD + 8 * c2;
          const v4u k0 = *(const v4u*)(WS_B(WS_KB) + src), k1 = *(const v4u*)(WS_B(WS_KB) + src + 8), v0 = *(const v4u*)(WS_B(WS_VB) + src), v1 = *(const v4u*)(WS_B(WS_VB) + src + 8);
          *(LAS v4u*)(kimg + off_a(j, c2)) = k0; *(LAS v4u*)(kimg + off_a(j, c2 + 1)) = k1; *(LAS v4u*)(vimg + off_a(j, c2)) = v0; *(LAS v4u*)(vimg + off_a(j, c2 + 1)) = v1; }
        { unsigned z_ = 0u; asm volatile("" : "+v"(z_)); const v4u zz = (v4u){z_, z_, z_, z_};
#pragma unroll
        for (int i = 0; i < 6; ++i) { const int n = lane + 64 * i, row = 8 + (n >> 4), c1 = n & 15; *(LAS v4u*)(kimg + off_a(row, c1)) = zz; *(LAS v4u*)(vimg + off_a(row, c1)) = zz; } }
        LDS_WAIT();
        sbm_step(kimg, vimg, qfl, qstride, bias2, L, o, R, lane, r - 4 * hh);
        LDS_WAIT();
    }
    const int* pt = (const int*)a.in[I_PT] + b * NPAGES;
    const float* ck = IN_F(I_CK); const float* cv = IN_F(I_CV);
    const int ch = r >> 1; const unsigned wconst = 512u * (ch >> 2) + 64u * hh + 8u * (lane & 1);
    f32x4 kr[8], vr[8];
#define SBS_LOAD(ti, hf) do { const int p_ = seg * SEGK + 32 * (ti); const size_t base_ = ((size_t)pt[p_ >> 7] * PAGE + (p_ & 127) + 16 * (hf) + hh) * (NHEAD * HD) + w * HD + 4 * r; \
        _Pragma("unroll") for (int i_ = 0; i_ < 8; ++i_) { kr[i_] = *(const f32x4*)(ck + base_ + (size_t)(2 * i_) * (NHEAD * HD)); vr[i_] = *(const f32x4*)(cv + base_ + (size_t)(2 * i_) * (NHEAD * HD)); } } while (0)
#define SBS_WRITE(hf) do { _Pragma("unroll") for (int i_ = 0; i_ < 8; ++i_) { \
        const unsigned off_ = 2048u * (2 * (hf) + (i_ >> 2)) + 64u * (2 * (i_ & 3)) + 16u * ((unsigned)(ch & 3) ^ (unsigned)((i_ >> 1) & 3)) + wconst; \
        v2u kk_, vv_; kk_.x = cvtpk(kr[i_].x, kr[i_].y); kk_.y = cvtpk(kr[i_].z, kr[i_].w); vv_.x = cvtpk(vr[i_].x, vr[i_].y); vv_.y = cvtpk(vr[i_].z, vr[i_].w); \
        *(LAS v2u*)(kimg + off_) = kk_; *(LAS v2u*)(vimg + off_) = vv_; } } while (0)
    SBS_LOAD(SEGK / 32 - 1, 1);
#pragma unroll 1
    for (int ti = SEGK / 32 - 1; ti >= 0; --ti) {
        SBS_WRITE(1);
        SBS_LOAD(ti, 0);
        SBS_WRITE(0);
        if (ti > 0) SBS_LOAD(ti - 1, 1);
        LDS_WAIT();
        sbm_step(kimg, vimg, qfl, qstride, bias2, L, o, R, lane, 64);
        LDS_WAIT();
    }
#undef SBS_LOAD
#undef SBS_WRITE
    if (r < 8) { float* dst = WS_F(WS_PART) + ((((size_t)b * NSEG + seg) * NHEAD + w) * 8 + r) * PART_STRIDE;
#pragma unroll
        for (int c = 0; c < 4; ++c)
#pragma unroll
            for (int g = 0; g < 4; ++g) *(f32x4*)(dst + 32 * c + 8 * g + 4 * hh) = (f32x4){o[c][4 * g], o[c][4 * g + 1], o[c][4 * g + 2], o[c][4 * g + 3]};
        if (hh == 0) dst[128] = R; }
}
__device__ __forceinline__ void phase_sbcombine(const Args& a, int bid, int nblk) {
    const int tid = tid_opaque(), lane = tid & 63, w = tid >> 6;
    static_assert(NSEG == 64, "one lane per segment");
    for (int item = bid * NWAVES + w; item < DECB * NHEAD * 8; item += nblk * NWAVES) {
        const int b = item >> 6, h = (item >> 3) & 7, i = item & 7;
        const float* p0 = WS_F(WS_PART) + (((size_t)b * NSEG * NHEAD + h) * 8 + i) * PART_STRIDE;
        const size_t sstride = (size_t)NHEAD * 8 * PART_STRIDE;
        const float rseg = p0[(size_t)lane * sstride + 128];
        float suf = rseg;
#pragma unroll
        for (int off = 1; off < 64; off <<= 1) { const float t = __shfl_down(suf, off); if (lane + off < 64) suf += t; }
        const float fac = __builtin_amdgcn_exp2f(suf - rseg);
        float o0 = 0.f, o1 = 0.f;
#pragma unroll 8
        for (int s = 0; s < NSEG; ++s) { const float f = __builtin_bit_cast(float, __builtin_amdgcn_readlane(__builtin_bit_cast(int, fac), s));
            o0 += f * p0[(size_t)s * sstride + lane]; o1 += f * p0[(size_t)s * sstride + 64 + lane]; }
        const float ss = wave_sum(o0 * o0 + o1 * o1);
        const float rstd = 1.0f / sqrtf(ss * (1.f / HD) + EPS);
        const float* gw = IN_F(I_GOB) + h * HD; bf16* dst = WS_B(WS_OM) + (size_t)(MP + b * DECT + i) * DM + DA + h * HD;
        dst[lane] = (bf16)f2bf(o0 * rstd * gw[lane]); dst[64 + lane] = (bf16)f2bf(o1 * rstd * gw[64 + lane]);
    }
}

constexpr int CTL_MIXQ = 4096;
__device__ __forceinline__ int queue_next(const Args& a, LAS unsigned char* lds, int tid, int qword) {
    LAS int* slot = (LAS int*)(lds + LDS_BYTES - 64);
    __syncthreads();
    if (tid == 0) *slot = (int)__hip_atomic_fetch_add((unsigned*)(a.ws + WS_CTL) + qword, 1u, __ATOMIC_RELAXED, __HIP_MEMORY_SCOPE_AGENT);
    __syncthreads();
    return *slot;
}
__device__ __forceinline__ void phase_mixer(const Args& a, LAS unsigned char* lds, int bid, int nblk, int qword = CTL_MIXQ, int ulo = 0, int uhi = 1 << 30) {
    const int tid = tid_opaque();
    constexpr int U0 = 32, U2 = U0 + 256 + DECB * NSEG, U3 = U2 + 64;
    static_assert(DECB * NSEG == 512, "two streaming units per prompt block");
    for (;;) {
        const int u = queue_next(a, lds, tid, qword) + ulo;
        if (u >= U3 || u >= uhi) break;
        if (u < U0) hgrn_chain_prompt(a, lds, u);
        else if (u < U2) { const int k = u - U0, g = k / 3, r3 = k - 3 * g;
            if (r3 == 0) sbm_unit_prompt(a, lds, g & 31, 7 - (g >> 5));
            else { const int v = 2 * g + r3 - 1; sbm_unit_sample(a, lds, v & 7, NSEG - 1 - (v >> 3)); } }
        else hgrn_unit(a, lds, 32 + (u - U2));
    }
}

enum { PH_MOD = 0, PH_CVT, PH_NORM1, PH_G1, PH_G2, PH_NORM2, PH_G3, PH_MIX, PH_G4, PH_NORM3, PH_G5, PH_G6, PH_FINAL, N_PHASES };

template <int PH> __device__ __forceinline__ void run_phase(const Args& a, LAS unsigned char* lds, int bid, int nblk) {
    if constexpr (PH == PH_MOD) phase_mod(a, lds, bid, nblk);
    else if constexpr (PH == PH_CVT) phase_cvt(a, lds, bid, nblk, 0, 2);
    else if constexpr (PH == PH_NORM1) phase_norm<false>(a, bid, nblk, true, IN_F(I_N1), WS_F(WS_MOD), NMODC, 0 * DM, 1 * DM);
    else if constexpr (PH == PH_G1) phase_gemm<1>(a, lds, bid, nblk);
    else if constexpr (PH == PH_G2) phase_gemm<2>(a, lds, bid, nblk);
    else if constexpr (PH == PH_NORM2) phase_norm<false>(a, bid, nblk, false, IN_F(I_NM), WS_F(WS_MOD), NMODC, 3 * DM, 4 * DM);
    else if constexpr (PH == PH_G3) phase_gemm<3>(a, lds, bid, nblk);
    else if constexpr (PH == PH_MIX) phase_mixer(a, lds, bid, nblk);
    else if constexpr (PH == PH_G4) phase_gemm<4>(a, lds, bid, nblk);
    else if constexpr (PH == PH_NORM3) phase_norm<false>(a, bid, nblk, false, IN_F(I_N2), WS_F(WS_MOD), NMODC, 6 * DM, 7 * DM);
    else if constexpr (PH == PH_G5) phase_gemm<5>(a, lds, bid, nblk);
    else if constexpr (PH == PH_G6) phase_gemm<6>(a, lds, bid, nblk);
    else phase_norm<true>(a, bid, nblk, false, IN_F(I_NF), WS_F(WS_FMOD), NFMODC, 0, DM);
}

#define XB_TMO      128
#define XB_XCNT(j)  (256  + 64 * (j))
#define XB_XSUB(j)  (1280 + 64 * (j))
#define XB_XGEN(j)  (2304 + 64 * (j))
#define XB_TOP      3328
#define XB_TOPGEN   3392
#define XCD_BAR_WORDS 3456
#define XB_SPIN_CAP (1u << 18)

__device__ __forceinline__ unsigned xb_ld(unsigned* p)              { return __hip_atomic_load(p, __ATOMIC_RELAXED, __HIP_MEMORY_SCOPE_AGENT); }
__device__ __forceinline__ unsigned xb_add(unsigned* p, unsigned v) { return __hip_atomic_fetch_add(p, v, __ATOMIC_RELAXED, __HIP_MEMORY_SCOPE_AGENT); }
__device__ __forceinline__ unsigned xb_xcc_id() { return (unsigned)__builtin_amdgcn_s_getreg((3 << 11) | 20) & 0xFu; }
#define XB_SPIN(cond, bar) do { unsigned _sp = 0; while (cond) { __builtin_amdgcn_s_sleep(1); \
    if ((++_sp & 255u) == 0u) { if (xb_ld(&(bar)[XB_TMO])) break; if (_sp > XB_SPIN_CAP) { atomicAdd(&(bar)[XB_TMO], 1u); break; } } } } while (0)

struct XcdBarrier {
    unsigned* bar; unsigned x;
    volatile LAS unsigned* st;
};

__device__ __forceinline__ XcdBarrier xcd_barrier_post(unsigned* bar, volatile LAS unsigned* st) {
    XcdBarrier b; b.bar = bar; b.x = xb_xcc_id(); b.st = st;
    if (threadIdx.x == 0) (void)xb_add(&bar[XB_XCNT(b.x)], 1u);
    return b;
}
__device__ __forceinline__ void xcd_barrier_complete(unsigned* bar, unsigned x, unsigned& nloc, unsigned& nx) {
    const unsigned G = gridDim.x * gridDim.y * gridDim.z;
    unsigned sum, cnt, mine, sp = 0u;
    for (;;) {
        sum = 0u; cnt = 0u; mine = 0u;
#pragma unroll
        for (unsigned j = 0; j < 16; ++j) { const unsigned c = xb_ld(&bar[XB_XCNT(j)]); sum += c; cnt += (c > 0u) ? 1u : 0u; mine = (j == x) ? c : mine; }
        if (sum == G) break;
        __builtin_amdgcn_s_sleep(1);
        if ((++sp & 255u) == 0u) { if (xb_ld(&bar[XB_TMO])) break; if (sp > XB_SPIN_CAP) { atomicAdd(&bar[XB_TMO], 1u); break; } }
    }
    nloc = mine > 0u ? mine : 1u; nx = cnt > 0u ? cnt : 1u;
}

__device__ __forceinline__ void xcd_barrier(const XcdBarrier& b) {
    asm volatile("s_waitcnt vmcnt(0)" ::: "memory");
    __syncthreads();
    if (threadIdx.x == 0) {
        unsigned* bar = b.bar;
        __builtin_amdgcn_s_waitcnt(0);
        unsigned nloc = b.st[0], nx = b.st[1];
        if (nloc == 0u) { xcd_barrier_complete(bar, b.x, nloc, nx); b.st[0] = nloc; b.st[1] = nx; }
        const unsigned old = xb_add(&bar[XB_XSUB(b.x)], 1u);
        const unsigned gen = old / nloc;
        if (old + 1u == (gen + 1u) * nloc) {
            __builtin_amdgcn_fence(__ATOMIC_RELEASE, "agent");
            asm volatile("s_waitcnt vmcnt(0)" ::: "memory");
            const unsigned og = xb_add(&bar[XB_TOP], 1u);
            const unsigned tg = og / nx;
            if (og + 1u == (tg + 1u) * nx) xb_add(&bar[XB_TOPGEN], 1u);
            else XB_SPIN(xb_ld(&bar[XB_TOPGEN]) == tg, bar);
            __builtin_amdgcn_fence(__ATOMIC_ACQUIRE, "agent");
            xb_add(&bar[XB_XGEN(b.x)], 1u);
            asm volatile("s_waitcnt vmcnt(0)" ::: "memory");
        } else {
            XB_SPIN(xb_ld(&bar[XB_XGEN(b.x)]) == gen, bar);
            __builtin_amdgcn_fence(__ATOMIC_ACQUIRE, "agent");
            asm volatile("s_waitcnt vmcnt(0)" ::: "memory");
        }
    }
    __syncthreads();
}


constexpr int LDS_BAR_OFF = LDS_BYTES;
constexpr int LDS_TOTAL = LDS_BYTES + 64;

__global__ void __launch_bounds__(NTHR, 2) mega_fwd(Args a) {
    extern __shared__ __attribute__((aligned(16))) unsigned char lds_raw[];
    LAS unsigned char* lds = (LAS unsigned char*)lds_raw;
    const int bid = (int)blockIdx.x, nblk = (int)gridDim.x;
    if (threadIdx.x < 16) ((LAS unsigned*)(lds + LDS_BAR_OFF))[threadIdx.x] = 0u;
    __syncthreads();
    XcdBarrier bar = xcd_barrier_post((unsigned*)(a.ws + WS_CTL), (volatile LAS unsigned*)(lds + LDS_BAR_OFF));
    run_phase<PH_MOD>(a, lds, bid, nblk);
    __syncthreads();
    run_phase<PH_CVT>(a, lds, bid, nblk);
    xcd_barrier(bar);
#ifdef PROBE_DUP_P0
    run_phase<PH_MOD>(a, lds, bid, nblk);
    __syncthreads();
    run_phase<PH_CVT>(a, lds, bid, nblk);
    xcd_barrier(bar);
#endif
    run_phase<PH_NORM1>(a, lds, bid, nblk);
    xcd_barrier(bar);
    run_phase<PH_G1>(a, lds, bid, nblk);
    xcd_barrier(bar);
#ifdef PROBE_DUP_G1
    run_phase<PH_G1>(a, lds, bid, nblk);
    xcd_barrier(bar);
#endif
    run_phase<PH_G2>(a, lds, bid, nblk);
    xcd_barrier(bar);
#ifdef PROBE_DUP_G2
    run_phase<PH_G2>(a, lds, bid, nblk);
    xcd_barrier(bar);
#endif
    run_phase<PH_NORM2>(a, lds, bid, nblk);
    xcd_barrier(bar);
#ifdef PROBE_DUP_N2
    run_phase<PH_NORM2>(a, lds, bid, nblk);
    xcd_barrier(bar);
#endif
    run_phase<PH_G3>(a, lds, bid, nblk);
    xcd_barrier(bar);
#ifdef PROBE_DUP_G3
    run_phase<PH_G3>(a, lds, bid, nblk);
    xcd_barrier(bar);
#endif
    phase_hprep(a, bid, nblk);
    xcd_barrier(bar);
    run_phase<PH_MIX>(a, lds, bid, nblk);
    xcd_barrier(bar);
#ifdef PROBE_DUP_MIX
    phase_mixer(a, lds, bid, nblk, CTL_MIXQ + 64, PROBE_MIX_LO, PROBE_MIX_HI);
    xcd_barrier(bar);
#endif
    phase_sbcombine(a, bid, nblk);
    xcd_barrier(bar);
    run_phase<PH_G4>(a, lds, bid, nblk);
    xcd_barrier(bar);
    run_phase<PH_NORM3>(a, lds, bid, nblk);
    xcd_barrier(bar);
    run_phase<PH_G5>(a, lds, bid, nblk);
    xcd_barrier(bar);
    run_phase<PH_G6>(a, lds, bid, nblk);
    xcd_barrier(bar);
    run_phase<PH_FINAL>(a, lds, bid, nblk);
}

extern "C" void kernel_launch(void* const* d_in, const int* in_sizes, int n_in, void* d_out, int out_size, void* d_ws, size_t ws_size, hipStream_t stream) {
    static int grid = 0;
    if (grid == 0) {
        if (n_in != N_IN || (size_t)out_size != OUT_TOTAL || ws_size < WS_END) { fprintf(stderr, "kernel_launch: unexpected shapes (n_in %d, out %d, ws %zu)\n", n_in, out_size, ws_size); grid = -1; return; }
        int dev = 0, cus = 0, per_cu = 0;
        if (hipGetDevice(&dev) != hipSuccess || hipDeviceGetAttribute(&cus, hipDeviceAttributeMultiprocessorCount, dev) != hipSuccess) { grid = -1; return; }
        if (hipFuncSetAttribute((const void*)mega_fwd, hipFuncAttributeMaxDynamicSharedMemorySize, LDS_TOTAL) != hipSuccess) { fprintf(stderr, "kernel_launch: hipFuncSetAttribute failed\n"); grid = -1; return; }
        if (hipOccupancyMaxActiveBlocksPerMultiprocessor(&per_cu, (const void*)mega_fwd, NTHR, LDS_TOTAL) != hipSuccess || per_cu < 1) { fprintf(stderr, "kernel_launch: occupancy query says %d blocks per CU\n", per_cu); grid = -1; (void)hipGetLastError(); return; }
        grid = cus;
    }
    if (grid < 0) return;
    (void)hipMemsetAsync((char*)d_ws + WS_CTL, 0, 65536, stream);
    Args a{};
    for (int i = 0; i < N_IN; ++i) a.in[i] = d_in[i];
    a.out = (float*)d_out; a.ws = (unsigned char*)d_ws;
    hipLaunchKernelGGL(mega_fwd, dim3(grid), dim3(NTHR), LDS_TOTAL, stream, a);
}
```

Measured before the change: 1.903 ms.

## Store residual stream in bf16, pipeline norm loads, split weight conversion, read args from kernarg

The residual stream X moves from fp32 to bf16 workspace storage, so the down-projection epilogues write bf16 and the later norms read it. This halves residual traffic but adds a rounding step on the running activations. The norm phase now processes four rows per wave with two register buffers, overlapping the loads of later rows with the math on earlier ones. Part of the weight conversion (down-proj 1, in and out projections) moves into the idle half of the grid during the first GEMM phase. Kernel arguments are read through the kernarg segment pointer instead of a copied struct, and several PROBE_DUP timing hooks are added.

```diff
diff --git a/kernel.hip b/kernel.hip
--- a/kernel.hip
+++ b/kernel.hip
@@ -26,7 +26,7 @@
 constexpr size_t WS_LF = 466 * MiB;
 constexpr size_t WS_OM = 500 * MiB;
 constexpr size_t WS_PART = 534 * MiB;
-constexpr size_t WS_END = 700 * MiB;
+constexpr size_t WS_END = 900 * MiB;
 
 #define GAS __attribute__((address_space(1)))
 #define LAS __attribute__((address_space(3)))
@@ -38,6 +38,8 @@
 typedef short bf16x8 __attribute__((ext_vector_type(8)));
 
 struct Args { const void* in[N_IN]; float* out; unsigned char* ws; };
+typedef const __attribute__((address_space(4))) Args& ArgsRef;
+typedef const __attribute__((address_space(4))) Args* ArgsPtr;
 
 __device__ __forceinline__ unsigned f2bf(float f) { unsigned u = __builtin_bit_cast(unsigned, f); return (u + 0x7fffu + ((u >> 16) & 1u)) >> 16; }
 __device__ __forceinline__ unsigned pk2(float lo, float hi) { return f2bf(lo) | (f2bf(hi) << 16); }
@@ -105,27 +107,29 @@
             }
     }
 };
-struct EpiResid {
-    static constexpr bool PERM = false, AFTER_DRAIN = false;
-    const float* xp; const float* xs; float* X; const float* gate; float scale;
+template <bool BASE_F32> struct EpiResid {
+    static constexpr bool PERM = true, AFTER_DRAIN = false;
+    const void* base; bf16_t* Xo; const float* gate; float scale;
     __device__ __forceinline__ void operator()(const f32x4 (&acc)[2][2][4][2], const Unit& u, int wr, int wc, int fr, int fq) const {
-        const int col0 = u.pn * BM + wc * 32 + 4 * fq;
+        const int col0 = u.pn * BM + wc * 32 + 8 * fq;
+        const float* gr = gate + (size_t)(u.pm >> 3) * NMODC;
+        f32x4 gv[2][2];
+#pragma unroll
+        for (int bj = 0; bj < 2; ++bj)
+#pragma unroll
+            for (int n = 0; n < 2; ++n) gv[bj][n] = *(const f32x4*)(gr + col0 + bj * HALF + 4 * n) * scale;
 #pragma unroll
         for (int ai = 0; ai < 2; ++ai)
 #pragma unroll
-            for (int m = 0; m < 4; ++m) {
-                const int row = u.pm * BM + ai * HALF + wr * 64 + m * 16 + fr;
-                if (row < MREAL) {
-                    const float* base = xp ? (row < MP ? xp + (size_t)row * DM : xs + (size_t)(row - MP) * DM) : X + (size_t)row * DM;
-                    const float* gr = gate + (size_t)mod_row(row) * NMODC;
-#pragma unroll
-                    for (int bj = 0; bj < 2; ++bj)
-#pragma unroll
-                        for (int n = 0; n < 2; ++n) { const int c = col0 + bj * HALF + n * 16;
-                            const f32x4 gv = *(const f32x4*)(gr + c), bv = *(const f32x4*)(base + c);
-                            *(f32x4*)(X + (size_t)row * DM + c) = bv + (gv * scale) * acc[ai][bj][m][n]; }
-                }
-            }
+            for (int m = 0; m < 4; ++m) { const size_t ro = (size_t)(u.pm * BM + ai * HALF + wr * 64 + m * 16 + fr) * DM + col0;
+#pragma unroll
+                for (int bj = 0; bj < 2; ++bj) { const size_t o = ro + bj * HALF;
+                    f32x4 b0, b1;
+                    if constexpr (BASE_F32) { b0 = *(const f32x4*)((const float*)base + o); b1 = *(const f32x4*)((const float*)base + o + 4); }
+                    else { const u32x4 h = *(const u32x4*)((const bf16_t*)base + o); b0 = (f32x4){bflo(h.x), bfhi(h.x), bflo(h.y), bfhi(h.y)}; b1 = (f32x4){bflo(h.z), bfhi(h.z), bflo(h.w), bfhi(h.w)}; }
+                    const f32x4 y0 = b0 + gv[bj][0] * acc[ai][bj][m][0], y1 = b1 + gv[bj][1] * acc[ai][bj][m][1];
+                    u32x4 w; w.x = cvt_pk_bf16(y0[0], y0[1]); w.y = cvt_pk_bf16(y0[2], y0[3]); w.z = cvt_pk_bf16(y1[0], y1[1]); w.w = cvt_pk_bf16(y1[2], y1[3]);
+                    *(u32x4*)(Xo + o) = w; } }
     }
 };
 struct EpiProj {
@@ -298,7 +302,7 @@
 #define WS_F(off) ((float*)(a.ws + (off)))
 #define WS_B(off) ((bf16*)(a.ws + (off)))
 
-__device__ __forceinline__ void phase_mod(const Args& a, LAS unsigned char* lds, int bid, int nblk) {
+__device__ __forceinline__ void phase_mod(ArgsRef a, LAS unsigned char* lds, int bid, int nblk) {
     const int tid = tid_opaque(), lane = tid & 63, w = tid >> 6;
     LAS float* sc = (LAS float*)lds;
     LAS float* red = (LAS float*)(lds + 98304);
@@ -345,48 +349,62 @@
         const int drow0 = mode == 0 ? n0 : ((n0 >> 7) * 256 + (mode == 2 ? 128 : 0) + (n0 & 127));
         cvt_item(W, K, N, WT, 64 * kb, n0, drow0, scr, lane); }
 }
-__device__ __forceinline__ void phase_cvt(const Args& a, LAS unsigned char* lds, int bid, int nblk, int first, int last) {
+template <int SEL> __device__ __forceinline__ void phase_cvt(ArgsRef a, LAS unsigned char* lds, int bid, int nblk) {
     const int tid = tid_opaque(), lane = tid & 63, w = tid >> 6;
     LAS float* scr = (LAS float*)(lds + w * 16384);
     const int gw = bid * NWAVES + w, ngw = nblk * NWAVES;
-    if (first <= 0 && 0 <= last) { cvt_matrix(IN_F(I_WG1), DM, DFF, WS_B(WS_WGU1), 1, scr, gw, ngw, lane); cvt_matrix(IN_F(I_WU1), DM, DFF, WS_B(WS_WGU1), 2, scr, gw, ngw, lane);
-                                   cvt_matrix(IN_F(I_WD1), DFF, DM, WS_B(WS_WD1), 0, scr, gw, ngw, lane); }
-    if (first <= 1 && 1 <= last) { cvt_matrix(IN_F(I_WIN), DM, DIN, WS_B(WS_WIN), 0, scr, gw, ngw, lane); cvt_matrix(IN_F(I_WOUT), DM, DM, WS_B(WS_WOUT), 0, scr, gw, ngw, lane); }
-    if (first <= 2 && 2 <= last) { cvt_matrix(IN_F(I_WG2), DM, DFF, WS_B(WS_WGU2), 1, scr, gw, ngw, lane); cvt_matrix(IN_F(I_WU2), DM, DFF, WS_B(WS_WGU2), 2, scr, gw, ngw, lane);
-                                   cvt_matrix(IN_F(I_WD2), DFF, DM, WS_B(WS_WD2), 0, scr, gw, ngw, lane); }
-}
-
-template <bool FINAL>
-__device__ __forceinline__ void phase_norm(const Args& a, int bid, int nblk, bool from_inputs, const float* gvec, const float* modp, int ldmod, int sh_off, int sc_off) {
+    if constexpr (SEL == 0) { cvt_matrix(IN_F(I_WG1), DM, DFF, WS_B(WS_WGU1), 1, scr, gw, ngw, lane); cvt_matrix(IN_F(I_WU1), DM, DFF, WS_B(WS_WGU1), 2, scr, gw, ngw, lane); }
+    if constexpr (SEL == 1) { cvt_matrix(IN_F(I_WD1), DFF, DM, WS_B(WS_WD1), 0, scr, gw, ngw, lane);
+                              cvt_matrix(IN_F(I_WIN), DM, DIN, WS_B(WS_WIN), 0, scr, gw, ngw, lane); cvt_matrix(IN_F(I_WOUT), DM, DM, WS_B(WS_WOUT), 0, scr, gw, ngw, lane); }
+    if constexpr (SEL == 2) { cvt_matrix(IN_F(I_WG2), DM, DFF, WS_B(WS_WGU2), 1, scr, gw, ngw, lane); cvt_matrix(IN_F(I_WU2), DM, DFF, WS_B(WS_WGU2), 2, scr, gw, ngw, lane);
+                              cvt_matrix(IN_F(I_WD2), DFF, DM, WS_B(WS_WD2), 0, scr, gw, ngw, lane); }
+}
+
+template <bool SRC_F32> struct NormRaw { f32x4 f[SRC_F32 ? 8 : 1]; v4u h[SRC_F32 ? 1 : 4]; };
+template <bool SRC_F32> __device__ __forceinline__ void norm_issue(NormRaw<SRC_F32>& R, ArgsRef a, int r, int lane) {
+    if constexpr (SRC_F32) { const float* xrow = r < MP ? IN_F(I_XP) + (size_t)r * DM : IN_F(I_XS) + (size_t)(r - MP) * DM; const GAS f32x4* p = (const GAS f32x4*)xrow + 2 * lane;
+#pragma unroll
+        for (int j = 0; j < 4; ++j) { R.f[2 * j] = p[128 * j]; R.f[2 * j + 1] = p[128 * j + 1]; } }
+    else { const GAS v4u* p = (const GAS v4u*)(WS_B(WS_X) + (size_t)r * DM) + lane;
+#pragma unroll
+        for (int j = 0; j < 4; ++j) R.h[j] = p[64 * j]; }
+}
+template <bool FINAL, bool SRC_F32> __device__ __forceinline__ void norm_finish(const NormRaw<SRC_F32>& R, ArgsRef a, int r, int lane, const float* gvec, const float* shp, const float* scp) {
+    f32x4 v[8];
+#pragma unroll
+    for (int j = 0; j < 4; ++j) {
+        if constexpr (SRC_F32) { v[2 * j] = R.f[2 * j]; v[2 * j + 1] = R.f[2 * j + 1]; }
+        else { const v4u h = R.h[j]; v[2 * j] = (f32x4){bflo(h.x), bfhi(h.x), bflo(h.y), bfhi(h.y)}; v[2 * j + 1] = (f32x4){bflo(h.z), bfhi(h.z), bflo(h.w), bfhi(h.w)}; } }
+    float s = 0.f;
+#pragma unroll
+    for (int j = 0; j < 8; ++j) s += (v[j].x * v[j].x + v[j].y * v[j].y) + (v[j].z * v[j].z + v[j].w * v[j].w);
+    const float rstd = 1.0f / sqrtf(wave_sum(s) * (1.f / DM) + EPS);
+#pragma unroll
+    for (int j = 0; j < 4; ++j) {
+        const int c = 8 * lane + 512 * j;
+        const f32x4 g0 = *(const f32x4*)(gvec + c), g1 = *(const f32x4*)(gvec + c + 4), c0 = *(const f32x4*)(scp + c), c1 = *(const f32x4*)(scp + c + 4), h0 = *(const f32x4*)(shp + c), h1 = *(const f32x4*)(shp + c + 4);
+        const f32x4 y0 = (v[2 * j] * rstd * g0) * (1.f + c0) + h0, y1 = (v[2 * j + 1] * rstd * g1) * (1.f + c1) + h1;
+        if constexpr (FINAL) { float* dst = (r < MP ? a.out + OFF_YP + (size_t)r * DM : a.out + OFF_YS + (size_t)(r - MP) * DM) + c; *(f32x4*)dst = y0; *(f32x4*)(dst + 4) = y1; }
+        else { v4u o; o.x = pk2(y0.x, y0.y); o.y = pk2(y0.z, y0.w); o.z = pk2(y1.x, y1.y); o.w = pk2(y1.z, y1.w); *(GAS v4u*)(WS_B(WS_XN) + (size_t)r * DM + c) = o; }
+        asm volatile("" ::: "memory");
+    }
+}
+template <bool FINAL, bool SRC_F32>
+__device__ __forceinline__ void phase_norm(ArgsRef a, int bid, int nblk, const float* gvec, const float* modp, int ldmod, int sh_off, int sc_off) {
     const int tid = tid_opaque(), lane = tid & 63, w = tid >> 6;
     const int gw = bid * NWAVES + w, ngw = nblk * NWAVES;
-    const int nrows = MREAL;
-    for (int r = gw; r < nrows; r += ngw) {
-        if (r >= MREAL) {
-            GAS v4u* o = (GAS v4u*)(WS_B(WS_XN) + (size_t)r * DM) + lane;
-#pragma unroll
-            for (int j = 0; j < 4; ++j) o[64 * j] = (v4u){0u, 0u, 0u, 0u};
-            continue;
-        }
-        const float* xrow = from_inputs ? (r < MP ? IN_F(I_XP) + (size_t)r * DM : IN_F(I_XS) + (size_t)(r - MP) * DM) : WS_F(WS_X) + (size_t)r * DM;
-        const GAS f32x4* xr = (const GAS f32x4*)xrow + lane;
-        f32x4 v[8]; float s = 0.f;
-#pragma unroll
-        for (int j = 0; j < 8; ++j) { v[j] = xr[64 * j]; s += (v[j].x * v[j].x + v[j].y * v[j].y) + (v[j].z * v[j].z + v[j].w * v[j].w); }
-        const float rstd = 1.0f / sqrtf(wave_sum(s) * (1.f / DM) + EPS);
-        const float* mr = modp + (size_t)mod_row(r) * ldmod;
-#pragma unroll
-        for (int j = 0; j < 8; ++j) {
-            const int c = 4 * (lane + 64 * j);
-            const f32x4 g = *(const f32x4*)(gvec + c), sh = *(const f32x4*)(mr + sh_off + c), sc = *(const f32x4*)(mr + sc_off + c);
-            const f32x4 y = (v[j] * rstd * g) * (1.f + sc) + sh;
-            if (FINAL) { float* dst = r < MP ? a.out + OFF_YP + (size_t)r * DM : a.out + OFF_YS + (size_t)(r - MP) * DM; *(f32x4*)(dst + c) = y; }
-            else { v2u o; o.x = pk2(y.x, y.y); o.y = pk2(y.z, y.w); *(GAS v2u*)(WS_B(WS_XN) + (size_t)r * DM + c) = o; }
-        }
-    }
-}
-
-__device__ __forceinline__ void hgrn_unit(const Args& a, LAS unsigned char* lds, int unit) {
+    for (int r0 = 4 * gw; r0 < MREAL; r0 += 4 * ngw) {
+        NormRaw<SRC_F32> A, B;
+        norm_issue<SRC_F32>(A, a, r0, lane); norm_issue<SRC_F32>(B, a, r0 + 1, lane);
+        const float* mr = modp + (size_t)mod_row(r0) * ldmod; const float* shp = mr + sh_off; const float* scp = mr + sc_off;
+        norm_finish<FINAL, SRC_F32>(A, a, r0, lane, gvec, shp, scp); norm_issue<SRC_F32>(A, a, r0 + 2, lane);
+        norm_finish<FINAL, SRC_F32>(B, a, r0 + 1, lane, gvec, shp, scp); norm_issue<SRC_F32>(B, a, r0 + 3, lane);
+        norm_finish<FINAL, SRC_F32>(A, a, r0 + 2, lane, gvec, shp, scp);
+        norm_finish<FINAL, SRC_F32>(B, a, r0 + 3, lane, gvec, shp, scp);
+    }
+}
+
+__device__ __forceinline__ void hgrn_unit(ArgsRef a, LAS unsigned char* lds, int unit) {
     const int tid = tid_opaque(), dv = tid & 127, g = tid >> 7;
     const bool smp = unit >= 32; const int u = smp ? unit - 32 : unit, b = u >> 3, h = u & 7;
     const int T = smp ? DECT : SEQ, row0 = smp ? MP + b * DECT : b * SEQ;
@@ -448,13 +466,13 @@
     for (int s = 0; s < 64; ++s) { const float p = __builtin_bit_cast(float, __builtin_amdgcn_readlane(__builtin_bit_cast(int, P), s));
         o0 += p * Vt[s * 128 + lane]; o1 += p * Vt[s * 128 + 64 + lane]; }
 }
-__device__ __forceinline__ void sb_finish(const Args& a, int row, int h, int lane, float o0, float o1) {
+__device__ __forceinline__ void sb_finish(ArgsRef a, int row, int h, int lane, float o0, float o1) {
     const float ss = wave_sum(o0 * o0 + o1 * o1);
     const float rstd = 1.0f / sqrtf(ss * (1.f / HD) + EPS);
     const float* gw = IN_F(I_GOB) + h * HD; bf16* dst = WS_B(WS_OM) + (size_t)row * DM + DA + h * HD;
     dst[lane] = (bf16)f2bf(o0 * rstd * gw[lane]); dst[64 + lane] = (bf16)f2bf(o1 * rstd * gw[64 + lane]);
 }
-__device__ __forceinline__ void sb_stage_bf16(const Args& a, LAS float* Kt, LAS float* Vt, int krow0, int nvalid, int h, int tid) {
+__device__ __forceinline__ void sb_stage_bf16(ArgsRef a, LAS float* Kt, LAS float* Vt, int krow0, int nvalid, int h, int tid) {
     const bf16* KB = WS_B(WS_KB); const bf16* VB = WS_B(WS_VB);
 #pragma unroll
     for (int i = 0; i < 2; ++i) { const int ch = tid + i * NTHR, r = ch >> 4, d0 = (ch & 15) * 8;
@@ -464,7 +482,7 @@
         kd[0] = bflo(kv.x); kd[1] = bfhi(kv.x); kd[2] = bflo(kv.y); kd[3] = bfhi(kv.y); kd[4] = bflo(kv.z); kd[5] = bfhi(kv.z); kd[6] = bflo(kv.w); kd[7] = bfhi(kv.w);
         vd[0] = bflo(vv.x); vd[1] = bfhi(vv.x); vd[2] = bflo(vv.y); vd[3] = bfhi(vv.y); vd[4] = bflo(vv.z); vd[5] = bfhi(vv.z); vd[6] = bflo(vv.w); vd[7] = bfhi(vv.w); }
 }
-__device__ __forceinline__ void sb_unit_prompt(const Args& a, LAS unsigned char* lds, int unit) {
+__device__ __forceinline__ void sb_unit_prompt(ArgsRef a, LAS unsigned char* lds, int unit) {
     const int tid = tid_opaque(), lane = tid & 63, w = tid >> 6;
     const int bh = unit >> 8, qb = unit & 255, b = bh >> 3, h = bh & 7, t = qb * 8 + w, row = b * SEQ + t;
     LAS float* Kt = (LAS float*)lds; LAS float* Vt = Kt + 64 * 129; LAS float* qs = Vt + 64 * 128;
@@ -481,7 +499,7 @@
     sb_finish(a, row, h, lane, o0, o1);
     __syncthreads();
 }
-__device__ __forceinline__ void sb_unit_sample(const Args& a, LAS unsigned char* lds, int unit) {
+__device__ __forceinline__ void sb_unit_sample(ArgsRef a, LAS unsigned char* lds, int unit) {
     const int tid = tid_opaque(), lane = tid & 63, w = tid >> 6;
     const int b = unit >> 3, h = unit & 7, row = MP + b * DECT + w;
     LAS float* Kt = (LAS float*)lds; LAS float* Vt = Kt + 64 * 129; LAS float* qs = Vt + 64 * 128;
@@ -563,12 +581,14 @@
     B[o] = (bf16)f2bf(v);
 }
 struct SEpiSwiGLU { bf16* H; int col0; __device__ __forceinline__ void operator()(int row, int col, float g, float u) const { H[(size_t)(MP + row) * DFF + col0 + col] = (bf16)f2bf(silu_f(g) * u); } };
-struct SEpiResid { const float* base  ; float* X; const float* gate; float scale; int col0;
-    __device__ __forceinline__ void operator()(int row, int col, float v, float) const { const int c = col0 + col;
-        X[(size_t)(MP + row) * DM + c] = base[(size_t)row * DM + c] + scale * gate[(size_t)(4 + (row >> 3)) * NMODC + c] * v; } };
+struct SEpiResid { const float* xs  ; bf16* X; const float* gate; float scale; int col0;
+    __device__ __forceinline__ void operator()(int row, int col, float v, float) const { const int c = col0 + col; const size_t o = (size_t)(MP + row) * DM + c;
+        const float b = xs ? xs[(size_t)row * DM + c] : bf2f(X[o]);
+        X[o] = (bf16)f2bf(b + scale * gate[(size_t)(4 + (row >> 3)) * NMODC + c] * v); } };
 struct SEpiProj { unsigned char* ws; float* out; int col0; __device__ __forceinline__ void operator()(int row, int col, float v, float) const { proj_store_sample(ws, out, row, col0 + col, v); } };
 
-template <int WHICH> __device__ __forceinline__ void phase_gemm(const Args& a, LAS unsigned char* lds, int bid, int nblk) {
+template <int WHICH, bool PROBE = false> __device__ __forceinline__ void phase_gemm(ArgsRef a, LAS unsigned char* lds, int bid, int nblk) {
+    bf16* const Xo = PROBE ? (bf16*)(a.ws + WS_PART + 200 * MiB) : WS_B(WS_X);
     using namespace pg8;
     if constexpr (WHICH == 1 || WHICH == 5) {
         const bf16* W = WS_B(WHICH == 1 ? WS_WGU1 : WS_WGU2);
@@ -578,13 +598,14 @@
         for (int j = bid - nblk / 2; j >= 0 && j < DFF / 32; j += nblk / 2) { const int n0 = 32 * j, wrow = (n0 >> 7) * 256 + (n0 & 127);
             SEpiSwiGLU SE{WS_B(WS_H), n0};
             sgemm64_unit<true>(WS_B(WS_XN) + (size_t)MP * DM, DM, W + (size_t)wrow * DM, W + (size_t)(wrow + 128) * DM, lds, SE); }
+        if constexpr (WHICH == 1) { if (bid >= nblk / 2) { __syncthreads(); phase_cvt<1>(a, lds, bid - nblk / 2, nblk - nblk / 2); } }
     } else if constexpr (WHICH == 2 || WHICH == 6) {
         const bf16* W = WS_B(WHICH == 2 ? WS_WD1 : WS_WD2);
         Gemm g{WS_B(WS_H), W, MP, DM, DFF}; StaticOrder S; S.init(MP, DM, nblk, bid);
-        EpiResid E{WHICH == 2 ? IN_F(I_XP) : nullptr, IN_F(I_XS), WS_F(WS_X), WS_F(WS_MOD) + (WHICH == 2 ? 2 : 8) * DM, 0.5f};
-        gemm_phase<EpiResid, StaticOrder, true, true>(lds, g, S, E);
-        for (int j = bid; j < DM / 32; j += nblk) {
-            SEpiResid SE{WHICH == 2 ? IN_F(I_XS) : WS_F(WS_X) + (size_t)MP * DM, WS_F(WS_X), WS_F(WS_MOD) + (WHICH == 2 ? 2 : 8) * DM, 0.5f, 32 * j};
+        EpiResid<WHICH == 2> E{WHICH == 2 ? (const void*)IN_F(I_XP) : (const void*)WS_B(WS_X), Xo, WS_F(WS_MOD) + (WHICH == 2 ? 2 : 8) * DM, 0.5f};
+        gemm_phase<EpiResid<WHICH == 2>, StaticOrder, true, true>(lds, g, S, E);
+        if (!PROBE) for (int j = bid; j < DM / 32; j += nblk) {
+            SEpiResid SE{WHICH == 2 ? IN_F(I_XS) : nullptr, WS_B(WS_X), WS_F(WS_MOD) + (WHICH == 2 ? 2 : 8) * DM, 0.5f, 32 * j};
             sgemm64_unit<false>(WS_B(WS_H) + (size_t)MP * DFF, DFF, W + (size_t)(32 * j) * DFF, W, lds, SE); }
     } else if constexpr (WHICH == 3) {
         Gemm g{WS_B(WS_XN), WS_B(WS_WIN), MP, DIN, DM}; StaticOrder S; S.init(MP, DIN, nblk, bid);
@@ -593,19 +614,20 @@
         for (int j = bid - nblk / 2; j >= 0 && j < DIN / 32; j += nblk / 2) {
             SEpiProj SE{a.ws, a.out, 32 * j};
             sgemm64_unit<false>(WS_B(WS_XN) + (size_t)MP * DM, DM, WS_B(WS_WIN) + (size_t)(32 * j) * DM, WS_B(WS_WIN), lds, SE); }
+        if (bid >= nblk / 2) { __syncthreads(); phase_cvt<2>(a, lds, bid - nblk / 2, nblk - nblk / 2); }
     } else {
         Gemm g{WS_B(WS_OM), WS_B(WS_WOUT), MP, DM, DM}; StaticOrder S; S.init(MP, DM, nblk, bid);
-        EpiResid E{nullptr, IN_F(I_XS), WS_F(WS_X), WS_F(WS_MOD) + 5 * DM, 1.0f};
-        gemm_phase<EpiResid, StaticOrder, true, true>(lds, g, S, E);
-        for (int j = bid; j < DM / 32; j += nblk) {
-            SEpiResid SE{WS_F(WS_X) + (size_t)MP * DM, WS_F(WS_X), WS_F(WS_MOD) + 5 * DM, 1.0f, 32 * j};
+        EpiResid<false> E{(const void*)WS_B(WS_X), Xo, WS_F(WS_MOD) + 5 * DM, 1.0f};
+        gemm_phase<EpiResid<false>, StaticOrder, true, true>(lds, g, S, E);
+        if (!PROBE) for (int j = bid; j < DM / 32; j += nblk) {
+            SEpiResid SE{nullptr, WS_B(WS_X), WS_F(WS_MOD) + 5 * DM, 1.0f, 32 * j};
             sgemm64_unit<false>(WS_B(WS_OM) + (size_t)MP * DM, DM, WS_B(WS_WOUT) + (size_t)(32 * j) * DM, WS_B(WS_WOUT), lds, SE); }
     }
 }
 
 constexpr size_t WS_QD = WS_PART + 48 * MiB, WS_KI = WS_QD + 17 * MiB, WS_DEC = WS_KI + 17 * MiB;
 static_assert(WS_DEC + 2 * MiB <= 700 * MiB, "workspace map");
-__device__ __forceinline__ void phase_hprep(const Args& a, int bid, int nblk) {
+__device__ __forceinline__ void phase_hprep(ArgsRef a, int bid, int nblk) {
     const int tid = tid_opaque(), lane = tid & 63, w = tid >> 6;
     const float* LF = WS_F(WS_LF); const bf16* QA = WS_B(WS_QA);
     for (int item = bid * NWAVES + w; item < NB * NHEAD * (SEQ / 32); item += nblk * NWAVES) {
@@ -630,7 +652,7 @@
 
 constexpr int HG_BUF = 25600, HG_QD = 0, HG_KI = 8192, HG_VV = 16384, HG_DEC = 24576, HG_SSX = 2 * HG_BUF;
 
-__device__ __forceinline__ void hgrn_chain_prompt(const Args& a, LAS unsigned char* lds, int u) {
+__device__ __forceinline__ void hgrn_chain_prompt(ArgsRef a, LAS unsigned char* lds, int u) {
     const int tid = tid_opaque(), lane = tid & 63, w = __builtin_amdgcn_readfirstlane(tid >> 6);
     const int b = u >> 3, h = u & 7, row00 = b * SEQ;
     const bf16* IA = WS_B(WS_IA); const bf16* GA = WS_B(WS_GA);
@@ -794,7 +816,7 @@
         { const s16x4 lo = vtr(vt + L.vb0 + 4096 + 512 * c), hi = vtr(vt + L.vb1 + 4096 + 512 * c); const bf16x8 vf = __builtin_shufflevector(lo, hi, 0, 1, 2, 3, 4, 5, 6, 7); o[c] = MFMA32(vf, p1, o[c]); }
     }
 }
-__device__ __forceinline__ void sbm_finish(const Args& a, const f32x16 (&o)[4], int row, int h, int lane) {
+__device__ __forceinline__ void sbm_finish(ArgsRef a, const f32x16 (&o)[4], int row, int h, int lane) {
     float ss = 0.f;
 #pragma unroll
     for (int c = 0; c < 4; ++c)
@@ -810,7 +832,7 @@
             v2u w; w.x = cvtpk(o[c][4 * g + 0] * rstd * gv.x, o[c][4 * g + 1] * rstd * gv.y); w.y = cvtpk(o[c][4 * g + 2] * rstd * gv.z, o[c][4 * g + 3] * rstd * gv.w);
             *(v2u*)(dst + d) = w; }
 }
-__device__ __forceinline__ void sbm_unit_prompt(const Args& a, LAS unsigned char* lds, int bh, int qb) {
+__device__ __forceinline__ void sbm_unit_prompt(ArgsRef a, LAS unsigned char* lds, int bh, int qb) {
     const int tid = tid_opaque(), lane = tid & 63, w = __builtin_amdgcn_readfirstlane(tid >> 6);
     const int b = bh >> 3, h = bh & 7, q0 = 256 * qb + 32 * w, idiag = 8 * qb + w;
     const SbLane L = sb_lane_init(lane);
@@ -853,7 +875,7 @@
 
 
 constexpr int SEGK = 256, NSEG = PAST / SEGK, PART_STRIDE = 132;
-__device__ __forceinline__ void sbm_unit_sample(const Args& a, LAS unsigned char* lds, int b, int seg) {
+__device__ __forceinline__ void sbm_unit_sample(ArgsRef a, LAS unsigned char* lds, int b, int seg) {
     const int tid = tid_opaque(), lane = tid & 63, w = __builtin_amdgcn_readfirstlane(tid >> 6);
     const SbLane L = sb_lane_init(lane);
     LAS unsigned char* kimg = lds + w * 16384; LAS unsigned char* vimg = kimg + 8192;
@@ -914,7 +936,7 @@
             for (int g = 0; g < 4; ++g) *(f32x4*)(dst + 32 * c + 8 * g + 4 * hh) = (f32x4){o[c][4 * g], o[c][4 * g + 1], o[c][4 * g + 2], o[c][4 * g + 3]};
         if (hh == 0) dst[128] = R; }
 }
-__device__ __forceinline__ void phase_sbcombine(const Args& a, int bid, int nblk) {
+__device__ __forceinline__ void phase_sbcombine(ArgsRef a, int bid, int nblk) {
     const int tid = tid_opaque(), lane = tid & 63, w = tid >> 6;
     static_assert(NSEG == 64, "one lane per segment");
     for (int item = bid * NWAVES + w; item < DECB * NHEAD * 8; item += nblk * NWAVES) {
@@ -938,14 +960,14 @@
 }
 
 constexpr int CTL_MIXQ = 4096;
-__device__ __forceinline__ int queue_next(const Args& a, LAS unsigned char* lds, int tid, int qword) {
+__device__ __forceinline__ int queue_next(ArgsRef a, LAS unsigned char* lds, int tid, int qword) {
     LAS int* slot = (LAS int*)(lds + LDS_BYTES - 64);
     __syncthreads();
     if (tid == 0) *slot = (int)__hip_atomic_fetch_add((unsigned*)(a.ws + WS_CTL) + qword, 1u, __ATOMIC_RELAXED, __HIP_MEMORY_SCOPE_AGENT);
     __syncthreads();
     return *slot;
 }
-__device__ __forceinline__ void phase_mixer(const Args& a, LAS unsigned char* lds, int bid, int nblk, int qword = CTL_MIXQ, int ulo = 0, int uhi = 1 << 30) {
+__device__ __forceinline__ void phase_mixer(ArgsRef a, LAS unsigned char* lds, int bid, int nblk, int qword = CTL_MIXQ, int ulo = 0, int uhi = 1 << 30) {
     const int tid = tid_opaque();
     constexpr int U0 = 32, U2 = U0 + 256 + DECB * NSEG, U3 = U2 + 64;
     static_assert(DECB * NSEG == 512, "two streaming units per prompt block");
@@ -962,20 +984,20 @@
 
 enum { PH_MOD = 0, PH_CVT, PH_NORM1, PH_G1, PH_G2, PH_NORM2, PH_G3, PH_MIX, PH_G4, PH_NORM3, PH_G5, PH_G6, PH_FINAL, N_PHASES };
 
-template <int PH> __device__ __forceinline__ void run_phase(const Args& a, LAS unsigned char* lds, int bid, int nblk) {
+template <int PH> __device__ __forceinline__ void run_phase(ArgsRef a, LAS unsigned char* lds, int bid, int nblk) {
     if constexpr (PH == PH_MOD) phase_mod(a, lds, bid, nblk);
-    else if constexpr (PH == PH_CVT) phase_cvt(a, lds, bid, nblk, 0, 2);
-    else if constexpr (PH == PH_NORM1) phase_norm<false>(a, bid, nblk, true, IN_F(I_N1), WS_F(WS_MOD), NMODC, 0 * DM, 1 * DM);
+    else if constexpr (PH == PH_CVT) phase_cvt<0>(a, lds, bid, nblk);
+    else if constexpr (PH == PH_NORM1) phase_norm<false, true>(a, bid, nblk, IN_F(I_N1), WS_F(WS_MOD), NMODC, 0 * DM, 1 * DM);
     else if constexpr (PH == PH_G1) phase_gemm<1>(a, lds, bid, nblk);
     else if constexpr (PH == PH_G2) phase_gemm<2>(a, lds, bid, nblk);
-    else if constexpr (PH == PH_NORM2) phase_norm<false>(a, bid, nblk, false, IN_F(I_NM), WS_F(WS_MOD), NMODC, 3 * DM, 4 * DM);
+    else if constexpr (PH == PH_NORM2) phase_norm<false, false>(a, bid, nblk, IN_F(I_NM), WS_F(WS_MOD), NMODC, 3 * DM, 4 * DM);
     else if constexpr (PH == PH_G3) phase_gemm<3>(a, lds, bid, nblk);
     else if constexpr (PH == PH_MIX) phase_mixer(a, lds, bid, nblk);
     else if constexpr (PH == PH_G4) phase_gemm<4>(a, lds, bid, nblk);
-    else if constexpr (PH == PH_NORM3) phase_norm<false>(a, bid, nblk, false, IN_F(I_N2), WS_F(WS_MOD), NMODC, 6 * DM, 7 * DM);
+    else if constexpr (PH == PH_NORM3) phase_norm<false, false>(a, bid, nblk, IN_F(I_N2), WS_F(WS_MOD), NMODC, 6 * DM, 7 * DM);
     else if constexpr (PH == PH_G5) phase_gemm<5>(a, lds, bid, nblk);
     else if constexpr (PH == PH_G6) phase_gemm<6>(a, lds, bid, nblk);
-    else phase_norm<true>(a, bid, nblk, false, IN_F(I_NF), WS_F(WS_FMOD), NFMODC, 0, DM);
+    else phase_norm<true, false>(a, bid, nblk, IN_F(I_NF), WS_F(WS_FMOD), NFMODC, 0, DM);
 }
 
 #define XB_TMO      128
@@ -1050,10 +1072,13 @@
 constexpr int LDS_BAR_OFF = LDS_BYTES;
 constexpr int LDS_TOTAL = LDS_BYTES + 64;
 
-__global__ void __launch_bounds__(NTHR, 2) mega_fwd(Args a) {
+__device__ __forceinline__ ArgsPtr args_opaque(ArgsPtr p) { asm volatile("" : "+s"(p)); return p; }
+__global__ void __launch_bounds__(NTHR, 2) mega_fwd(Args a_) {
     extern __shared__ __attribute__((aligned(16))) unsigned char lds_raw[];
     LAS unsigned char* lds = (LAS unsigned char*)lds_raw;
     const int bid = (int)blockIdx.x, nblk = (int)gridDim.x;
+    ArgsPtr kp = (ArgsPtr)__builtin_amdgcn_kernarg_segment_ptr();
+#define a (*args_opaque(kp))
     if (threadIdx.x < 16) ((LAS unsigned*)(lds + LDS_BAR_OFF))[threadIdx.x] = 0u;
     __syncthreads();
     XcdBarrier bar = xcd_barrier_post((unsigned*)(a.ws + WS_CTL), (volatile LAS unsigned*)(lds + LDS_BAR_OFF));
@@ -1069,6 +1094,10 @@
 #endif
     run_phase<PH_NORM1>(a, lds, bid, nblk);
     xcd_barrier(bar);
+#ifdef PROBE_DUP_N1
+    run_phase<PH_NORM1>(a, lds, bid, nblk);
+    xcd_barrier(bar);
+#endif
     run_phase<PH_G1>(a, lds, bid, nblk);
     xcd_barrier(bar);
 #ifdef PROBE_DUP_G1
@@ -1095,6 +1124,10 @@
 #endif
     phase_hprep(a, bid, nblk);
     xcd_barrier(bar);
+#ifdef PROBE_DUP_HP
+    phase_hprep(a, bid, nblk);
+    xcd_barrier(bar);
+#endif
     run_phase<PH_MIX>(a, lds, bid, nblk);
     xcd_barrier(bar);
 #ifdef PROBE_DUP_MIX
@@ -1103,15 +1136,32 @@
 #endif
     phase_sbcombine(a, bid, nblk);
     xcd_barrier(bar);
+#ifdef PROBE_DUP_CB
+    phase_sbcombine(a, bid, nblk);
+    xcd_barrier(bar);
+#endif
     run_phase<PH_G4>(a, lds, bid, nblk);
     xcd_barrier(bar);
+#ifdef PROBE_DUP_G4
+    phase_gemm<4, true>(a, lds, bid, nblk);
+    xcd_barrier(bar);
+#endif
     run_phase<PH_NORM3>(a, lds, bid, nblk);
     xcd_barrier(bar);
     run_phase<PH_G5>(a, lds, bid, nblk);
     xcd_barrier(bar);
     run_phase<PH_G6>(a, lds, bid, nblk);
     xcd_barrier(bar);
+#ifdef PROBE_DUP_G6
+    phase_gemm<6, true>(a, lds, bid, nblk);
+    xcd_barrier(bar);
+#endif
     run_phase<PH_FINAL>(a, lds, bid, nblk);
+#ifdef PROBE_DUP_FIN
+    xcd_barrier(bar);
+    run_phase<PH_FINAL>(a, lds, bid, nblk);
+#endif
+#undef a
 }
 
 extern "C" void kernel_launch(void* const* d_in, const int* in_sizes, int n_in, void* d_out, int out_size, void* d_ws, size_t ws_size, hipStream_t stream) {
```

Result: no change. 1.877 ms (-1.4%).
